# Kernel optimization log

Measured on AMD Instinct MI355X. Metric: run time of the kernel, lower is better.

The kernel has to match this reference:

```python
"""Hybrid diffusion / flow-matching backbone over latent tokens with an un-noised context prefix.

Each of DEPTH layers: adaLN-modulated RMSNorm -> half-step SwiGLU FFN (x1/2) -> adaLN-modulated RMSNorm ->
one combined input projection whose columns are split into four parallel head groups
(GLA linear attention | Mamba-2 SSD | mLSTM matrix memory | S5 complex-diagonal SSM + GLU), every mixer
bidirectional (one scan per direction, summed) -> concatenation -> one output projection -> half-step SwiGLU FFN.
Context tokens use the same weights, are modulated by c_ctx, and read only context tokens; each latent scan
starts from its own direction's final context state. SSD and S5 scan the latent grid column-major, GLA and mLSTM
row-major. Final RMSNorm on the latent stream.

Inputs: x (BATCH, SEQ, D_MODEL); c (BATCH, D_MODEL); ctx (BATCH, CTX_LEN, D_MODEL); c_ctx (D_MODEL,);
per-layer weights stacked on a leading DEPTH axis. Output: (BATCH, SEQ, D_MODEL).
"""
import math, functools
import jax
import jax.numpy as jnp
from jax import lax
import numpy as np

D_MODEL = 1024
BATCH = 4
SEQ = 8192
DEPTH = 4

CTX_LEN = 256
GRID_W = 64
N_MIXERS = 4
GROUP_W = D_MODEL // N_MIXERS
D_MIX = N_MIXERS * GROUP_W
HEAD_DIM = 64
N_HEADS = GROUP_W // HEAD_DIM
CHUNK = 64
CONV_W = 3
EPS = 1e-6
D_FF = 2816
N_MOD = 9
GLA_RANK = 16
GLA_NORMALISER = 16.0
SSD_STATE = 64
SSD_GROUPS = 2
SSD_CONV_CH = GROUP_W + 2 * SSD_GROUPS * SSD_STATE
S5_CH = 16
S5_GROUPS = GROUP_W // S5_CH
S5_STATE = 64
GLA_COLS = 4 * GROUP_W + 2 * GLA_RANK
SSD_COLS = SSD_CONV_CH + GROUP_W + 2 * N_HEADS
MLSTM_COLS = 4 * GROUP_W + 4 * N_HEADS
S5_COLS = GROUP_W
IN_COLS = GLA_COLS + SSD_COLS + MLSTM_COLS + S5_COLS


def _rmsnorm(t, g):
    tf = t.astype(jnp.float32)
    return (tf * lax.rsqrt(jnp.mean(tf * tf, axis=-1, keepdims=True) + EPS)).astype(t.dtype) * g


def _modnorm(t, m, j, g):
    return _rmsnorm(t, g) * (1.0 + m[:, :, 3 * j + 1]) + m[:, :, 3 * j]


def _gated_add(t, m, j, y, weight):
    return t + (weight * m[:, :, 3 * j + 2] * y).astype(t.dtype)


def _swiglu(h, w_in, w_out):
    gate, up = jnp.split(h @ w_in, 2, axis=-1)
    return (jax.nn.silu(gate) * up) @ w_out


def _split(p, sizes):
    idx = [int(i) for i in np.cumsum(sizes)[:-1]]
    return jnp.split(p, idx, axis=-1)


def _heads(t, n=N_HEADS):
    b, l, _ = t.shape
    return t.reshape(b, l, n, -1).transpose(0, 2, 1, 3)


def _merge(t):
    b, h, l, d = t.shape
    return t.transpose(0, 2, 1, 3).reshape(b, l, h * d)


def _head_rmsnorm(o, g):
    o = o * lax.rsqrt(jnp.mean(o * o, axis=-1, keepdims=True) + EPS)
    return _merge(o) * g


def _dwconv(t, w, bias):
    y = lax.conv_general_dilated(t, w.astype(t.dtype)[:, None, :], window_strides=(1,), padding='SAME',
                                 dimension_numbers=('NWC', 'WIO', 'NWC'), feature_group_count=t.shape[-1])
    return y + bias


def _to_col_major(t, rows):
    b, l, ch = t.shape
    return t.reshape(b, rows, GRID_W, ch).transpose(0, 2, 1, 3).reshape(b, l, ch)


def _to_row_major(t, rows):
    b, l, ch = t.shape
    return t.reshape(b, GRID_W, rows, ch).transpose(0, 2, 1, 3).reshape(b, l, ch)


def _to_chunks(t):
    b, h, l = t.shape[:3]
    return jnp.moveaxis(t.reshape((b, h, l // CHUNK, CHUNK) + t.shape[3:]), 2, 0)


def _from_chunks(t):
    t = jnp.moveaxis(t, 0, 2)
    return t.reshape(t.shape[:2] + (-1,) + t.shape[4:])


def _causal_mask():
    return jnp.tril(jnp.ones((CHUNK, CHUNK), dtype=bool))


def _flip_time(t, reverse):
    return jnp.flip(t, axis=2) if reverse else t


def _bidirectional(runs, ctx_ins, lat_ins):
    """runs[d](inputs, state0) -> (out, final_state); inputs/outputs have time on axis 2.
    Direction d scans the context from a zero state, then the latent sequence from that final context state."""
    out_c, out_l = [], []
    for d in range(2):
        rev = d == 1
        oc, state = runs[d](tuple(_flip_time(t, rev) for t in ctx_ins[d]), None)
        ol, _ = runs[d](tuple(_flip_time(t, rev) for t in lat_ins[d]), state)
        out_c.append(_flip_time(oc, rev))
        out_l.append(_flip_time(ol, rev))
    return out_c[0] + out_c[1], out_l[0] + out_l[1]


def _gla_run(inp, state):
    q, k, v, g = inp
    if state is None:
        state = jnp.zeros(q.shape[:2] + (q.shape[-1], v.shape[-1]), jnp.float32)
    mask = _causal_mask()

    def step(s, blk):
        qc, kc, vc, gc = blk
        b = jnp.cumsum(gc, axis=2)
        q_t = qc * jnp.exp(b)
        att = jnp.where(mask, jnp.einsum('bhtd,bhsd->bhts', q_t, kc * jnp.exp(-b)), 0.0)
        o = jnp.einsum('bhts,bhsv->bhtv', att, vc) + jnp.einsum('bhtd,bhdv->bhtv', q_t, s)
        b_last = b[:, :, -1:, :]
        s = jnp.exp(b_last[:, :, 0])[..., None] * s + jnp.einsum('bhsd,bhsv->bhdv', kc * jnp.exp(b_last - b), vc)
        return s, o

    s, o = lax.scan(step, state, tuple(_to_chunks(t) for t in inp))
    return _from_chunks(o), s


def _gla_mixer(pc, px, w_lr2, b_lr2, g_out):
    def prep(p):
        q, k, v, r, lr_f, lr_b = _split(p, [GROUP_W, GROUP_W, GROUP_W, GROUP_W, GLA_RANK, GLA_RANK])
        q = _heads(q) * HEAD_DIM ** -0.5
        k, v = _heads(k), _heads(v)
        ins = tuple((q, k, v, _heads(jax.nn.log_sigmoid(lr @ w_lr2[d] + b_lr2[d]) / GLA_NORMALISER))
                    for d, lr in enumerate((lr_f, lr_b)))
        return ins, r

    ins_c, r_c = prep(pc)
    ins_x, r_x = prep(px)
    o_c, o_x = _bidirectional((_gla_run, _gla_run), ins_c, ins_x)
    return (_head_rmsnorm(o_c, g_out) * jax.nn.silu(r_c), _head_rmsnorm(o_x, g_out) * jax.nn.silu(r_x))


def _ssd_run(inp, state):
    c_in, b_in, xdt, a = inp
    if state is None:
        state = jnp.zeros(b_in.shape[:2] + (b_in.shape[-1], xdt.shape[-1]), jnp.float32)
    mask = _causal_mask()

    def step(s, blk):
        cc, bc, xc, ac = blk
        cum = jnp.cumsum(ac, axis=-1)
        decay = jnp.exp(jnp.where(mask, cum[..., :, None] - cum[..., None, :], -jnp.inf))
        scores = jnp.einsum('bhtn,bhsn->bhts', cc, bc) * decay
        y = (jnp.einsum('bhts,bhsp->bhtp', scores, xc)
             + jnp.exp(cum)[..., None] * jnp.einsum('bhtn,bhnp->bhtp', cc, s))
        w = jnp.exp(cum[..., -1:] - cum)[..., None]
        s = jnp.exp(cum[..., -1])[..., None, None] * s + jnp.einsum('bhsn,bhsp->bhnp', bc * w, xc)
        return s, y

    s, y = lax.scan(step, state, tuple(_to_chunks(t) for t in inp))
    return _from_chunks(y), s


def _ssd_mixer(pc, px, conv_w, conv_b, a_log, dt_bias, d_skip, g_out):
    hpg = N_HEADS // SSD_GROUPS
    neg_a = -jnp.exp(a_log.astype(jnp.float32))

    def prep(p):
        b, l, _ = p.shape
        xbc, z, dt = _split(p, [SSD_CONV_CH, GROUP_W, 2 * N_HEADS])
        xs, bm, cm = _split(jax.nn.silu(_dwconv(xbc, conv_w, conv_b)),
                            [GROUP_W, SSD_GROUPS * SSD_STATE, SSD_GROUPS * SSD_STATE])
        xs = _heads(xs)
        bm = jnp.repeat(_heads(bm, SSD_GROUPS), hpg, axis=1)
        cm = jnp.repeat(_heads(cm, SSD_GROUPS), hpg, axis=1)
        dt = jax.nn.softplus(dt.reshape(b, l, 2, N_HEADS) + dt_bias).transpose(2, 0, 3, 1)
        ins = tuple((cm, bm, xs * dt[d][..., None], dt[d] * neg_a[d][:, None]) for d in range(2))
        return ins, xs, z

    ins_c, xs_c, z_c = prep(pc)
    ins_x, xs_x, z_x = prep(px)
    o_c, o_x = _bidirectional((_ssd_run, _ssd_run), ins_c, ins_x)

    def out(o, xs, z):
        return _rmsnorm(_merge(o + d_skip[:, None, None] * xs) * jax.nn.silu(z), g_out)

    return out(o_c, xs_c, z_c), out(o_x, xs_x, z_x)


def _mlstm_run(inp, state):
    q, k, v, ig, lf = inp
    if state is None:
        bh = q.shape[:2]
        state = (jnp.zeros(bh + (q.shape[-1], v.shape[-1]), jnp.float32),
                 jnp.zeros(bh + (q.shape[-1],), jnp.float32),
                 jnp.zeros(bh, jnp.float32))
    mask = _causal_mask()

    def step(carry, blk):
        c_s, n_s, m_s = carry
        qc, kc, vc, ic, fc = blk
        f_cum = jnp.cumsum(fc, axis=-1)
        log_intra = jnp.where(mask, f_cum[..., :, None] - f_cum[..., None, :] + ic[..., None, :], -jnp.inf)
        log_inter = f_cum + m_s[..., None]
        m = jnp.maximum(log_inter, jnp.max(log_intra, axis=-1))
        w = jnp.einsum('bhtd,bhsd->bhts', qc, kc) * jnp.exp(log_intra - m[..., None])
        w_inter = jnp.exp(log_inter - m)
        num = jnp.einsum('bhts,bhsv->bhtv', w, vc) + w_inter[..., None] * jnp.einsum('bhtd,bhdv->bhtv', qc, c_s)
        den = jnp.sum(w, axis=-1) + w_inter * jnp.einsum('bhtd,bhd->bht', qc, n_s)
        h = num / jnp.maximum(jnp.abs(den), jnp.exp(-m))[..., None]
        m_new = m[..., -1]
        decay = jnp.exp(f_cum[..., -1] + m_s - m_new)
        k_w = kc * jnp.exp(f_cum[..., -1:] - f_cum + ic - m_new[..., None])[..., None]
        c_s = decay[..., None, None] * c_s + jnp.einsum('bhsd,bhsv->bhdv', k_w, vc)
        n_s = decay[..., None] * n_s + jnp.sum(k_w, axis=2)
        return (c_s, n_s, m_new), h

    final, h = lax.scan(step, state, tuple(_to_chunks(t) for t in inp))
    return _from_chunks(h), final


def _mlstm_mixer(pc, px, conv_w, conv_b, gate_bias, g_out):
    def prep(p):
        b, l, _ = p.shape
        qk, v, o, gates = _split(p, [2 * GROUP_W, GROUP_W, GROUP_W, 4 * N_HEADS])
        q, k = jnp.split(jax.nn.silu(_dwconv(qk, conv_w, conv_b)), 2, axis=-1)
        q, k, v = _heads(q), _heads(k) * HEAD_DIM ** -0.5, _heads(v)
        g = (gates.reshape(b, l, 2, 2, N_HEADS) + gate_bias).transpose(2, 3, 0, 4, 1)
        ins = tuple((q, k, v, g[d, 0], jax.nn.log_sigmoid(g[d, 1])) for d in range(2))
        return ins, o

    ins_c, o_c = prep(pc)
    ins_x, o_x = prep(px)
    h_c, h_x = _bidirectional((_mlstm_run, _mlstm_run), ins_c, ins_x)
    return (_head_rmsnorm(h_c, g_out) * jax.nn.sigmoid(o_c), _head_rmsnorm(h_x, g_out) * jax.nn.sigmoid(o_x))


def _s5_discretise(a_re, a_im, log_step, b_re, b_im):
    a_re = jnp.minimum(a_re.astype(jnp.float32), -1e-4)
    a_im = a_im.astype(jnp.float32)
    b_re, b_im = b_re.astype(jnp.float32), b_im.astype(jnp.float32)
    step = jnp.exp(log_step.astype(jnp.float32))[:, None]
    mag = jnp.exp(a_re * step)
    abar_re, abar_im = mag * jnp.cos(a_im * step), mag * jnp.sin(a_im * step)
    den = a_re * a_re + a_im * a_im
    nr, ni = abar_re - 1.0, abar_im
    coef_re = (nr * a_re + ni * a_im) / den
    coef_im = (ni * a_re - nr * a_im) / den
    bbar_re = coef_re[..., None] * b_re - coef_im[..., None] * b_im
    bbar_im = coef_re[..., None] * b_im + coef_im[..., None] * b_re
    return abar_re, abar_im, bbar_re, bbar_im


def _complex_linear_combine(e1, e2):
    ar1, ai1, br1, bi1 = e1
    ar2, ai2, br2, bi2 = e2
    return (ar2 * ar1 - ai2 * ai1, ar2 * ai1 + ai2 * ar1,
            ar2 * br1 - ai2 * bi1 + br2, ar2 * bi1 + ai2 * br1 + bi2)


def _s5_run(abar_re, abar_im, bbar_re, bbar_im, c_re, c_im, inp, state):
    (u,) = inp
    bu_re = jnp.einsum('bglj,gnj->bgln', u, bbar_re)
    bu_im = jnp.einsum('bglj,gnj->bgln', u, bbar_im)
    if state is not None:
        h_re0, h_im0 = state
        bu_re = bu_re.at[:, :, 0].add(abar_re * h_re0 - abar_im * h_im0)
        bu_im = bu_im.at[:, :, 0].add(abar_re * h_im0 + abar_im * h_re0)
    shape = (1, abar_re.shape[0], u.shape[2], abar_re.shape[1])
    a_re = jnp.broadcast_to(abar_re[None, :, None, :], shape)
    a_im = jnp.broadcast_to(abar_im[None, :, None, :], shape)
    _, _, h_re, h_im = lax.associative_scan(_complex_linear_combine, (a_re, a_im, bu_re, bu_im), axis=2)
    y = jnp.einsum('bgln,gjn->bglj', h_re, c_re) - jnp.einsum('bgln,gjn->bglj', h_im, c_im)
    return y, (h_re[:, :, -1], h_im[:, :, -1])


def _s5_mixer(pc, px, a_re, a_im, log_step, b_re, b_im, c_re, c_im, d_skip, w_glu, b_glu):
    c_re, c_im = c_re.astype(jnp.float32), c_im.astype(jnp.float32)
    runs = tuple(functools.partial(_s5_run, *_s5_discretise(a_re[d], a_im[d], log_step[d], b_re, b_im), c_re, c_im)
                 for d in range(2))

    def groups(p):
        b, l, _ = p.shape
        return (p.reshape(b, l, S5_GROUPS, S5_CH).transpose(0, 2, 1, 3),)

    u_c, u_x = groups(pc), groups(px)
    y_c, y_x = _bidirectional(runs, (u_c, u_c), (u_x, u_x))

    def out(y, p):
        b, _, l, _ = y.shape
        y = y.transpose(0, 2, 1, 3).reshape(b, l, GROUP_W) + d_skip * p
        g = jax.nn.gelu(y)
        return g * jax.nn.sigmoid(g @ w_glu + b_glu)

    return out(y_c, pc), out(y_x, px)


def _token_mixing(hc, hx, rows, w_in, gla_w_lr2, gla_b_lr2, gla_g_norm, ssd_conv_w, ssd_conv_b, ssd_a_log,
                  ssd_dt_bias, ssd_d, ssd_g_norm, ml_conv_w, ml_conv_b, ml_gate_bias, ml_g_norm, s5_a_re, s5_a_im,
                  s5_log_step, s5_b_re, s5_b_im, s5_c_re, s5_c_im, s5_d, s5_w_glu, s5_b_glu):
    sizes = [GLA_COLS, SSD_COLS, MLSTM_COLS, S5_COLS]
    gla_c, ssd_c, ml_c, s5_c = _split((hc @ w_in).astype(jnp.float32), sizes)
    gla_x, ssd_x, ml_x, s5_x = _split((hx @ w_in).astype(jnp.float32), sizes)
    a_c, a_x = _gla_mixer(gla_c, gla_x, gla_w_lr2, gla_b_lr2, gla_g_norm)
    b_c, b_x = _ssd_mixer(ssd_c, _to_col_major(ssd_x, rows), ssd_conv_w, ssd_conv_b, ssd_a_log, ssd_dt_bias,
                          ssd_d, ssd_g_norm)
    m_c, m_x = _mlstm_mixer(ml_c, ml_x, ml_conv_w, ml_conv_b, ml_gate_bias, ml_g_norm)
    d_c, d_x = _s5_mixer(s5_c, _to_col_major(s5_x, rows), s5_a_re, s5_a_im, s5_log_step, s5_b_re, s5_b_im,
                         s5_c_re, s5_c_im, s5_d, s5_w_glu, s5_b_glu)
    out_c = jnp.concatenate([a_c, b_c, m_c, d_c], axis=-1)
    out_x = jnp.concatenate([a_x, _to_row_major(b_x, rows), m_x, _to_row_major(d_x, rows)], axis=-1)
    return out_c, out_x


def setup_inputs(seed: int = 0) -> dict:
    key = jax.random.key(seed)
    ks = iter(jax.random.split(key, 48))
    f32 = jnp.float32
    L, D = DEPTH, D_MODEL

    def nrm(shape, scale):
        return jax.random.normal(next(ks), shape, f32) * scale

    def gain(shape):
        return 1.0 + nrm(shape, 0.02)

    def log_uniform(shape, lo, hi):
        return jax.random.uniform(next(ks), shape, f32, math.log(lo), math.log(hi))

    ssd_dt = jnp.exp(log_uniform((L, 2, N_HEADS), 1e-3, 1e-1))
    ml_gate_bias = jnp.stack([nrm((L, 2, N_HEADS), 0.1),
                              jnp.linspace(3.0, 6.0, N_HEADS, dtype=f32) + nrm((L, 2, N_HEADS), 0.1)], axis=2)
    return {
        'x': nrm((BATCH, SEQ, D), 1.0),
        'c': nrm((BATCH, D), 1.0),
        'ctx': nrm((BATCH, CTX_LEN, D), 1.0),
        'c_ctx': nrm((D,), 1.0),
        'w_mod': nrm((L, D, N_MOD * D), 0.5 * D ** -0.5),
        'b_mod': nrm((L, N_MOD * D), 0.02),
        'g_norm': gain((L, 3, D)),
        'ffn_w_in': nrm((L, 2, D, 2 * D_FF), D ** -0.5),
        'ffn_w_out': nrm((L, 2, D_FF, D), D_FF ** -0.5),
        'w_in': nrm((L, D, IN_COLS), D ** -0.5),
        'w_out': nrm((L, D_MIX, D), D_MIX ** -0.5),
        'gla_w_lr2': nrm((L, 2, GLA_RANK, GROUP_W), GLA_RANK ** -0.5),
        'gla_b_lr2': 1.0 + nrm((L, 2, GROUP_W), 0.1),
        'gla_g_norm': gain((L, GROUP_W)),
        'ssd_conv_w': nrm((L, CONV_W, SSD_CONV_CH), CONV_W ** -0.5),
        'ssd_conv_b': nrm((L, SSD_CONV_CH), 0.02),
        'ssd_a_log': jnp.log(jax.random.uniform(next(ks), (L, 2, N_HEADS), f32, 1.0, 16.0)),
        'ssd_dt_bias': ssd_dt + jnp.log(-jnp.expm1(-ssd_dt)),
        'ssd_d': gain((L, N_HEADS)),
        'ssd_g_norm': gain((L, GROUP_W)),
        'ml_conv_w': nrm((L, CONV_W, 2 * GROUP_W), CONV_W ** -0.5),
        'ml_conv_b': nrm((L, 2 * GROUP_W), 0.02),
        'ml_gate_bias': ml_gate_bias,
        'ml_g_norm': gain((L, GROUP_W)),
        's5_a_re': -0.5 + nrm((L, 2, S5_GROUPS, S5_STATE), 0.01),
        's5_a_im': jnp.pi * jnp.arange(S5_STATE, dtype=f32) + nrm((L, 2, S5_GROUPS, S5_STATE), 0.01),
        's5_log_step': log_uniform((L, 2, S5_GROUPS), 1e-3, 1e-1),
        's5_b_re': nrm((L, S5_GROUPS, S5_STATE, S5_CH), (2 * S5_CH) ** -0.5),
        's5_b_im': nrm((L, S5_GROUPS, S5_STATE, S5_CH), (2 * S5_CH) ** -0.5),
        's5_c_re': nrm((L, S5_GROUPS, S5_CH, S5_STATE), (2 * S5_STATE) ** -0.5),
        's5_c_im': nrm((L, S5_GROUPS, S5_CH, S5_STATE), (2 * S5_STATE) ** -0.5),
        's5_d': nrm((L, GROUP_W), 1.0),
        's5_w_glu': nrm((L, GROUP_W, GROUP_W), GROUP_W ** -0.5),
        's5_b_glu': nrm((L, GROUP_W), 0.02),
        'g_final': gain((D,)),
    }


def reference(x, c, ctx, c_ctx, w_mod, b_mod, g_norm, ffn_w_in, ffn_w_out, w_in, w_out, gla_w_lr2, gla_b_lr2,
              gla_g_norm, ssd_conv_w, ssd_conv_b, ssd_a_log, ssd_dt_bias, ssd_d, ssd_g_norm, ml_conv_w, ml_conv_b,
              ml_gate_bias, ml_g_norm, s5_a_re, s5_a_im, s5_log_step, s5_b_re, s5_b_im, s5_c_re, s5_c_im, s5_d,
              s5_w_glu, s5_b_glu, g_final):
    bsz = x.shape[0]
    rows = x.shape[1] // GRID_W
    for l in range(DEPTH):
        last = l == DEPTH - 1
        m_x = (jax.nn.silu(c) @ w_mod[l] + b_mod[l]).reshape(bsz, 1, N_MOD, D_MODEL)
        m_c = (jax.nn.silu(c_ctx) @ w_mod[l] + b_mod[l]).reshape(1, 1, N_MOD, D_MODEL)
        x = _gated_add(x, m_x, 0, _swiglu(_modnorm(x, m_x, 0, g_norm[l, 0]), ffn_w_in[l, 0], ffn_w_out[l, 0]), 0.5)
        ctx = _gated_add(ctx, m_c, 0, _swiglu(_modnorm(ctx, m_c, 0, g_norm[l, 0]), ffn_w_in[l, 0], ffn_w_out[l, 0]), 0.5)
        o_c, o_x = _token_mixing(
            _modnorm(ctx, m_c, 1, g_norm[l, 1]), _modnorm(x, m_x, 1, g_norm[l, 1]), rows, w_in[l],
            gla_w_lr2[l], gla_b_lr2[l], gla_g_norm[l], ssd_conv_w[l], ssd_conv_b[l], ssd_a_log[l], ssd_dt_bias[l],
            ssd_d[l], ssd_g_norm[l], ml_conv_w[l], ml_conv_b[l], ml_gate_bias[l], ml_g_norm[l], s5_a_re[l],
            s5_a_im[l], s5_log_step[l], s5_b_re[l], s5_b_im[l], s5_c_re[l], s5_c_im[l], s5_d[l], s5_w_glu[l],
            s5_b_glu[l])
        x = _gated_add(x, m_x, 1, o_x @ w_out[l], 1.0)
        x = _gated_add(x, m_x, 2, _swiglu(_modnorm(x, m_x, 2, g_norm[l, 2]), ffn_w_in[l, 1], ffn_w_out[l, 1]), 0.5)
        if not last:
            ctx = _gated_add(ctx, m_c, 1, o_c @ w_out[l], 1.0)
            ctx = _gated_add(ctx, m_c, 2, _swiglu(_modnorm(ctx, m_c, 2, g_norm[l, 2]), ffn_w_in[l, 1], ffn_w_out[l, 1]), 0.5)
    return _rmsnorm(x, g_final)
```

## Files before the change

### kernel.hip

```cpp
#include <hip/hip_runtime.h>
#include <hip/hip_cooperative_groups.h>
#include <cstdio>
namespace cg = cooperative_groups;

#define LAS __attribute__((address_space(3)))
typedef unsigned short bf16_t;
typedef short bf16x8 __attribute__((ext_vector_type(8)));
typedef float f32x4 __attribute__((ext_vector_type(4)));
typedef unsigned u32x4 __attribute__((ext_vector_type(4)));
typedef unsigned u32x2 __attribute__((ext_vector_type(2)));
typedef LAS unsigned char* lds_t;

constexpr int DM = 1024, NB = 4, SEQ = 8192, DEPTH = 4, CTXL = 256;
constexpr int NLAT = NB * SEQ, NCTX = NB * CTXL, NT = NLAT + NCTX;
constexpr int DFF = 2816, NIN = 3128, NINP = 3328;
constexpr int GLA_Q = 0, GLA_K = 256, GLA_V = 512, GLA_R = 768;
constexpr int SSD_X = 1056, SSD_B = 1312, SSD_C = 1440, SSD_Z = 1568;
constexpr int ML_Q = 1832, ML_V = 2344, ML_O = 2600;
constexpr int S50 = 2872;
constexpr int PGW = 96;
constexpr float EPS = 1e-6f;

constexpr size_t SZ_WFI = (size_t)DEPTH * 2 * 5632 * 1024 * 2;
constexpr size_t SZ_WFO = (size_t)DEPTH * 2 * 1024 * 2816 * 2;
constexpr size_t SZ_WIN = (size_t)DEPTH * NINP * 1024 * 2;
constexpr size_t SZ_WOUT = (size_t)DEPTH * 1024 * 1024 * 2;
constexpr size_t SZ_WGLU = (size_t)DEPTH * 256 * 256 * 2;
constexpr size_t SZ_MODS = (size_t)DEPTH * 5 * 9216 * 4;
constexpr size_t SZ_CTXX = (size_t)NCTX * 1024 * 4;
constexpr size_t SZ_H = (size_t)NT * 1024 * 2;
constexpr size_t SZ_PB = (size_t)NT * NINP * 2;
constexpr size_t SZ_PG = (size_t)NT * PGW * 4;
constexpr size_t SZ_GB = (size_t)NT * 256 * 2;
constexpr size_t WS_WFI = 0;
constexpr size_t WS_WFO = WS_WFI + SZ_WFI;
constexpr size_t WS_WIN = WS_WFO + SZ_WFO;
constexpr size_t WS_WOUT = WS_WIN + SZ_WIN;
constexpr size_t WS_WGLU = WS_WOUT + SZ_WOUT;
constexpr size_t WS_MODS = WS_WGLU + SZ_WGLU;
constexpr size_t WS_CTXX = WS_MODS + SZ_MODS;
constexpr size_t WS_H = WS_CTXX + SZ_CTXX;
constexpr size_t WS_H2 = WS_H + SZ_H;
constexpr size_t WS_PB = WS_H2 + SZ_H;
constexpr size_t WS_PG = WS_PB + SZ_PB;
constexpr size_t WS_GB = WS_PG + SZ_PG;
constexpr size_t WS_BAR = WS_GB + SZ_GB;
constexpr size_t SZ_BAR = 16384;
constexpr size_t WS_SLAB = WS_BAR + SZ_BAR;
constexpr size_t SZ_SLAB = (size_t)11 * NCTX * 1024 * 4;
constexpr size_t WS_END = WS_SLAB + SZ_SLAB;

struct Params {
    const float* in[35];
    float* out;
    unsigned char* ws;
};
typedef const __attribute__((address_space(4))) Params* cparams_t;
#define CPR const __attribute__((address_space(4))) Params&
__device__ __forceinline__ cparams_t getP() { cparams_t p = (cparams_t)__builtin_amdgcn_kernarg_segment_ptr(); asm volatile("" : "+s"(p)); return p; }
enum { I_X = 0, I_C, I_CTX, I_CCTX, I_WMOD, I_BMOD, I_GNORM, I_FFNWIN, I_FFNWOUT, I_WIN, I_WOUT, I_GLAW, I_GLAB, I_GLAG,
       I_SSDCW, I_SSDCB, I_SSDALOG, I_SSDDTB, I_SSDD, I_SSDG, I_MLCW, I_MLCB, I_MLGB, I_MLG, I_S5ARE, I_S5AIM, I_S5LS,
       I_S5BRE, I_S5BIM, I_S5CRE, I_S5CIM, I_S5D, I_S5WGLU, I_S5BGLU, I_GFINAL };

__device__ __forceinline__ float bf2f(unsigned b) { return __uint_as_float(b << 16); }
typedef __bf16 bf16x2_t __attribute__((ext_vector_type(2)));
typedef float f32x2_t __attribute__((ext_vector_type(2)));
__device__ __forceinline__ unsigned cvt_pk_bf16(float lo, float hi) { const f32x2_t f = {lo, hi}; return __builtin_bit_cast(unsigned, __builtin_convertvector(f, bf16x2_t)); }
__device__ __forceinline__ bf16_t f2bf(float f) { return (bf16_t)(cvt_pk_bf16(f, 0.f) & 0xffffu); }
__device__ __forceinline__ float bflo(unsigned w) { return __uint_as_float(w << 16); }
__device__ __forceinline__ float bfhi(unsigned w) { return __uint_as_float(w & 0xffff0000u); }
__device__ __forceinline__ float sigmoidf_(float x) { return 1.0f / (1.0f + __expf(-x)); }
__device__ __forceinline__ float siluf_(float x) { return x * sigmoidf_(x); }
__device__ __forceinline__ float logsigf_(float x) { return fminf(x, 0.f) - __logf(1.0f + __expf(-fabsf(x))); }
__device__ __forceinline__ float softplusf_(float x) { return fmaxf(x, 0.f) + __logf(1.0f + __expf(-fabsf(x))); }
__device__ __forceinline__ float geluf_(float x) { const float u = 0.7978845608028654f * (x + 0.044715f * x * x * x); return x * sigmoidf_(2.0f * u); }

__device__ __forceinline__ int tok_row(int seg, int b, int p, bool colmajor) {
    if (seg == 0) return NLAT + b * CTXL + p;
    return b * SEQ + (colmajor ? ((p & 127) * 64 + (p >> 7)) : p);
}

__device__ __forceinline__ int opaque_tid() { int t = threadIdx.x; asm volatile("" : "+v"(t) :: "memory"); return t; }
__device__ __forceinline__ float shfl_idx(float v, int srclane) { return __int_as_float(__builtin_amdgcn_ds_bpermute(srclane << 2, __float_as_int(v))); }
template <bool TRANS, int KSTEPS, int SA, int SB, bool SAFE = false>
__device__ __forceinline__ void mma_tile(f32x4& acc, lds_t As, int arow0, lds_t Bs, int brow0, int fr, int fq) {
#pragma unroll
    for (int kk = 0; kk < KSTEPS; ++kk) {
        const bf16x8 a = *(const LAS bf16x8*)(As + (arow0 + fr) * SA + kk * 64 + fq * 16);
        const bf16x8 b = *(const LAS bf16x8*)(Bs + (brow0 + fr) * SB + kk * 64 + fq * 16);
        if (SAFE) asm volatile("s_waitcnt lgkmcnt(0)" ::: "memory");
        if (TRANS) acc = __builtin_amdgcn_mfma_f32_16x16x32_bf16(b, a, acc, 0, 0, 0);
        else acc = __builtin_amdgcn_mfma_f32_16x16x32_bf16(a, b, acc, 0, 0, 0);
    }
}
constexpr int LDT = 144;

namespace pg8 {
constexpr int BM = 256, BK = 64, HALF = 128, HTB = HALF * BK * 2, STAGE_BYTES = 8 * HTB, NXCD = 8, WGM = 8;
__device__ __forceinline__ int lds_byte(int r, int c) { const int st = (r >> 4) * 2 + (c >> 5), rr = r & 15, cc = c & 31, ob = rr * 64 + cc * 2; return st * 1024 + (ob ^ (((ob >> 9) & 1) << 5)); }
__device__ __forceinline__ void stage_rc(int b, int& R, int& C) { const int st = b / 1024, sb = b % 1024, swz = sb ^ (((sb >> 9) & 1) << 5); R = (st >> 1) * 16 + swz / 64; C = (st & 1) * 32 + (swz % 64) / 2; }
__device__ __forceinline__ int perm32(int rho) { const int n = rho >> 4, i = rho & 15; return 8 * (i >> 2) + 4 * n + (i & 3); }
struct Unit { int pm, pn, ks; };
struct Gemm { const bf16_t* A; const bf16_t* Bt; int M, N, K, lda, ldb; };
struct StaticOrder {
    int nM, nN, nwg, G, c;
    __device__ void init(int M, int N, int G_, int c_) { nM = M / BM; nN = N / BM; nwg = nM * nN; G = G_; c = c_; }
    __device__ bool next(int i, Unit& u) const {
        const long L = (long)i * G + c; if (L >= nwg) return false;
        int wgid = (int)L; { const int q = nwg / NXCD, r = nwg % NXCD, xcd = wgid % NXCD, off = wgid / NXCD; wgid = (xcd < r ? xcd * (q + 1) : r * (q + 1) + (xcd - r) * q) + off; }
        const int nig = WGM * nN, gid = wgid / nig, fm = gid * WGM, gsz = (nM - fm) < WGM ? (nM - fm) : WGM;
        u.pm = fm + ((wgid % nig) % gsz); u.pn = (wgid % nig) / gsz; u.ks = 0; return true;
    }
};
struct SplitKOrder {
    int nN, nks, n, G, c;
    __device__ void init(int M, int N, int nks_, int G_, int c_) { nN = N / BM; nks = nks_; n = (M / BM) * nN * nks; G = G_; c = c_; }
    __device__ bool next(int i, Unit& u) const { const long L = (long)i * G + c; if (L >= n) return false; const int l = (int)L; u.ks = l % nks; const int r = l / nks; u.pn = r % nN; u.pm = r / nN; return true; }
};
template <class Epi, class Sched>
__device__ __forceinline__ void gemm_phase(lds_t lds, const Gemm g, const Sched& S, const Epi& E) {
    const int tid = opaque_tid(), wid = __builtin_amdgcn_readfirstlane(tid >> 6), lane = tid & 63, wr = wid >> 2, wc = wid & 3, fr = lane & 15, fq = lane >> 4;
    const int K = g.K, nt = K / BK;
    unsigned voffA[2], voffB[2];
#pragma unroll
    for (int i = 0; i < 2; ++i) { int R, C; stage_rc(tid * 16 + i * 8192, R, C); const int Rb = Epi::PERM ? ((R & ~31) + perm32(R & 31)) : R;
        voffA[i] = (unsigned)(R * g.lda + C) * 2u; voffB[i] = (unsigned)(Rb * g.ldb + C) * 2u; }
    const size_t kstep = (size_t)(BK * 2);
    const size_t hstepA = (size_t)HALF * g.lda * 2, hstepB = (size_t)HALF * g.ldb * 2;
    const size_t tstepA = 2 * hstepA, tstepB = 2 * hstepB, kslice = (size_t)K * 2;
    const unsigned ldsw = (unsigned)wid * 1024u;
    const int aoff = lds_byte(wr * 64 + fr, fq * 8), boff = lds_byte(wc * 32 + fr, fq * 8);
#define PG8_SA(b, h) (((b) * 2 + (h)) * HTB)
#define PG8_SB(b, h) ((4 + (b) * 2 + (h)) * HTB)
#define PG8_STAGE(bufoff, gbase, voff) do { _Pragma("unroll") for (int _i = 0; _i < 2; ++_i) \
        __builtin_amdgcn_global_load_lds((const unsigned*)((const char*)(gbase) + (voff)[_i]), (LAS unsigned*)(lds + (bufoff) + ldsw + _i * 8192), 16, 0, 0); } while (0)
#define PG8_LDA(dst, b, h) do { _Pragma("unroll") for (int m = 0; m < 4; ++m) _Pragma("unroll") for (int k = 0; k < 2; ++k) dst[m][k] = *(const LAS bf16x8*)(lds + PG8_SA(b, h) + aoff + m * 2048 + k * 1024); } while (0)
#define PG8_LDB(dst, b, h) do { _Pragma("unroll") for (int n = 0; n < 2; ++n) _Pragma("unroll") for (int k = 0; k < 2; ++k) dst[n][k] = *(const LAS bf16x8*)(lds + PG8_SB(b, h) + boff + n * 2048 + k * 1024); } while (0)
#define PG8_MMA(ai, bj, At, Bt) do { __builtin_amdgcn_s_setprio(1); _Pragma("unroll") for (int m = 0; m < 4; ++m) _Pragma("unroll") for (int n = 0; n < 2; ++n) _Pragma("unroll") for (int k = 0; k < 2; ++k) \
        acc[ai][bj][m][n] = __builtin_amdgcn_mfma_f32_16x16x32_bf16(Bt[n][k], At[m][k], acc[ai][bj][m][n], 0, 0, 0); __builtin_amdgcn_s_setprio(0); } while (0)
#define PG8_WAIT_V(n) asm volatile("s_waitcnt vmcnt(" #n ")" ::: "memory")
#define PG8_WAIT_L(n) asm volatile("s_waitcnt lgkmcnt(" #n ")" ::: "memory")
#define PG8_BAR __builtin_amdgcn_s_barrier()
#define PG8_SCHED __builtin_amdgcn_sched_barrier(0)
    Unit cur, nxt; int ui = 0;
    if (!S.next(0, cur)) return;
    f32x4 acc[2][2][4][2];
#pragma unroll
    for (int a = 0; a < 2; ++a)
#pragma unroll
        for (int b = 0; b < 2; ++b)
#pragma unroll
            for (int m = 0; m < 4; ++m)
#pragma unroll
                for (int n = 0; n < 2; ++n) acc[a][b][m][n] = (f32x4){0.f, 0.f, 0.f, 0.f};
    bf16x8 At[4][2], B0[2][2], B1[2][2];
    const char* cA = (const char*)g.A + (size_t)cur.pm * tstepA + (size_t)cur.ks * kslice; const char* cB = (const char*)g.Bt + (size_t)cur.pn * tstepB + (size_t)cur.ks * kslice;
    PG8_STAGE(PG8_SB(0, 0), cB, voffB); PG8_STAGE(PG8_SA(0, 0), cA, voffA); PG8_STAGE(PG8_SB(0, 1), cB + hstepB, voffB); PG8_STAGE(PG8_SA(0, 1), cA + hstepA, voffA);
    if (wr == 1) PG8_BAR;
    PG8_WAIT_V(4); PG8_BAR;
    PG8_STAGE(PG8_SB(1, 0), cB + kstep, voffB); PG8_STAGE(PG8_SA(1, 0), cA + kstep, voffA); PG8_STAGE(PG8_SB(1, 1), cB + hstepB + kstep, voffB);
    PG8_WAIT_V(6); PG8_BAR;
    for (;;) {
        const bool has_next = S.next(ui + 1, nxt);
        const char* nA = has_next ? (const char*)g.A + (size_t)nxt.pm * tstepA + (size_t)nxt.ks * kslice : cA; const char* nB = has_next ? (const char*)g.Bt + (size_t)nxt.pn * tstepB + (size_t)nxt.ks * kslice : cB;
        for (int t = 0; t < nt; t += 2) {
            const bool last = (t == nt - 2);
            const char* a1 = cA + (size_t)(t + 1) * kstep;
            const char* a2 = last ? nA : cA + (size_t)(t + 2) * kstep; const char* b2 = last ? nB : cB + (size_t)(t + 2) * kstep;
            const char* a3 = a2 + kstep; const char* b3 = b2 + kstep;
            PG8_LDB(B0, 0, 0); PG8_SCHED; PG8_LDA(At, 0, 0); PG8_STAGE(PG8_SA(1, 1), a1 + hstepA, voffA);
            PG8_WAIT_L(8); PG8_BAR; PG8_WAIT_L(0); PG8_MMA(0, 0, At, B0); PG8_BAR; PG8_SCHED;
            PG8_LDB(B1, 0, 1); PG8_STAGE(PG8_SB(0, 0), b2, voffB);
            PG8_BAR; PG8_WAIT_L(0); PG8_MMA(0, 1, At, B1); PG8_BAR;
            PG8_LDA(At, 0, 1); PG8_STAGE(PG8_SA(0, 0), a2, voffA);
            PG8_BAR; PG8_WAIT_L(0); PG8_MMA(1, 0, At, B0); PG8_BAR; PG8_SCHED;
            PG8_STAGE(PG8_SB(0, 1), b2 + hstepB, voffB);
            PG8_WAIT_V(6); PG8_BAR; PG8_MMA(1, 1, At, B1); PG8_BAR;
            PG8_LDB(B0, 1, 0); PG8_SCHED; PG8_LDA(At, 1, 0); PG8_STAGE(PG8_SA(0, 1), a2 + hstepA, voffA);
            PG8_WAIT_L(8); PG8_BAR; PG8_WAIT_L(0); PG8_MMA(0, 0, At, B0); PG8_BAR; PG8_SCHED;
            PG8_LDB(B1, 1, 1); PG8_STAGE(PG8_SB(1, 0), b3, voffB);
            PG8_BAR; PG8_WAIT_L(0); PG8_MMA(0, 1, At, B1); PG8_BAR;
            PG8_LDA(At, 1, 1); PG8_STAGE(PG8_SA(1, 0), a3, voffA);
            PG8_BAR; PG8_WAIT_L(0); PG8_MMA(1, 0, At, B0); PG8_BAR; PG8_SCHED;
            PG8_STAGE(PG8_SB(1, 1), b3 + hstepB, voffB);
            PG8_WAIT_V(6); PG8_BAR; PG8_MMA(1, 1, At, B1); PG8_BAR;
        }
        { const int t2 = opaque_tid(); E(acc, cur, wr, wc, t2 & 15, (t2 & 63) >> 4); }
        if (!has_next) break;
#pragma unroll
        for (int a = 0; a < 2; ++a)
#pragma unroll
            for (int b = 0; b < 2; ++b)
#pragma unroll
                for (int m = 0; m < 4; ++m)
#pragma unroll
                    for (int n = 0; n < 2; ++n) acc[a][b][m][n] = (f32x4){0.f, 0.f, 0.f, 0.f};
        cur = nxt; cA = nA; cB = nB; ++ui;
    }
    PG8_WAIT_V(0);
    if (wr == 0) PG8_BAR;
    PG8_BAR;
#undef PG8_SA
#undef PG8_SB
#undef PG8_STAGE
#undef PG8_LDA
#undef PG8_LDB
#undef PG8_MMA
#undef PG8_WAIT_V
#undef PG8_WAIT_L
#undef PG8_BAR
#undef PG8_SCHED
}
}
using pg8::Unit;

struct EpiSwiGLU {
    static constexpr bool PERM = true;
    bf16_t* O;
    __device__ __forceinline__ void operator()(const f32x4 (&acc)[2][2][4][2], const Unit& u, int wr, int wc, int fr, int fq) const {
        const int row0 = u.pm * 256 + wr * 64 + fr, col0 = u.pn * 128 + wc * 32 + 8 * fq;
#pragma unroll
        for (int ai = 0; ai < 2; ++ai)
#pragma unroll
            for (int m = 0; m < 4; ++m) {
                bf16_t* rowp = O + (size_t)(row0 + ai * 128 + m * 16) * DFF + col0;
                const f32x4 g0 = acc[ai][0][m][0], g1 = acc[ai][0][m][1], u0 = acc[ai][1][m][0], u1 = acc[ai][1][m][1];
                u32x4 w;
                w.x = cvt_pk_bf16(siluf_(g0[0]) * u0[0], siluf_(g0[1]) * u0[1]);
                w.y = cvt_pk_bf16(siluf_(g0[2]) * u0[2], siluf_(g0[3]) * u0[3]);
                w.z = cvt_pk_bf16(siluf_(g1[0]) * u1[0], siluf_(g1[1]) * u1[1]);
                w.w = cvt_pk_bf16(siluf_(g1[2]) * u1[2], siluf_(g1[3]) * u1[3]);
                *(u32x4*)rowp = w;
                asm volatile("" ::: "memory");
            }
    }
};
struct EpiResid {
    static constexpr bool PERM = false;
    float* xlat; float* xctx; const float* gate_l; float coef;
    __device__ __forceinline__ void operator()(const f32x4 (&acc)[2][2][4][2], const Unit& u, int wr, int wc, int fr, int fq) const {
        float* base; int mod;
        if (u.pm < 128) { base = xlat + (size_t)u.pm * 256 * 1024; mod = u.pm >> 5; } else { base = xctx + (size_t)(u.pm - 128) * 256 * 1024; mod = 4; }
        const int col0 = u.pn * 256 + wc * 32 + 4 * fq;
        const float* gp = gate_l + mod * 9216 + col0;
        float* rbase = base + (size_t)(wr * 64 + fr) * 1024 + col0;
#pragma unroll
        for (int bj = 0; bj < 2; ++bj) {
            f32x4 xv[2][2][4];
#pragma unroll
            for (int n = 0; n < 2; ++n)
#pragma unroll
                for (int ai = 0; ai < 2; ++ai)
#pragma unroll
                    for (int m = 0; m < 4; ++m) xv[n][ai][m] = *(const f32x4*)(rbase + (size_t)(ai * 128 + m * 16) * 1024 + bj * 128 + n * 16);
            const f32x4 gv0 = *(const f32x4*)(gp + bj * 128) * coef, gv1 = *(const f32x4*)(gp + bj * 128 + 16) * coef;
#pragma unroll
            for (int n = 0; n < 2; ++n)
#pragma unroll
                for (int ai = 0; ai < 2; ++ai)
#pragma unroll
                    for (int m = 0; m < 4; ++m)
                        *(f32x4*)(rbase + (size_t)(ai * 128 + m * 16) * 1024 + bj * 128 + n * 16) = xv[n][ai][m] + (n == 0 ? gv0 : gv1) * acc[ai][bj][m][n];
            asm volatile("" ::: "memory");
        }
    }
};
struct EpiSlab {
    static constexpr bool PERM = false;
    float* slab;
    __device__ __forceinline__ void operator()(const f32x4 (&acc)[2][2][4][2], const Unit& u, int wr, int wc, int fr, int fq) const {
        float* base = slab + ((size_t)u.ks * NCTX + (size_t)u.pm * 256) * 1024;
        const int col0 = u.pn * 256 + wc * 32 + 4 * fq;
#pragma unroll
        for (int ai = 0; ai < 2; ++ai)
#pragma unroll
            for (int m = 0; m < 4; ++m) {
                float* rowp = base + (size_t)(wr * 64 + fr + ai * 128 + m * 16) * 1024 + col0;
#pragma unroll
                for (int bj = 0; bj < 2; ++bj)
#pragma unroll
                    for (int n = 0; n < 2; ++n) *(f32x4*)(rowp + bj * 128 + n * 16) = acc[ai][bj][m][n];
                asm volatile("" ::: "memory");
            }
    }
};
struct EpiInProj {
    static constexpr bool PERM = true;
    bf16_t* Pb; float* Pg;
    __device__ __forceinline__ void operator()(const f32x4 (&acc)[2][2][4][2], const Unit& u, int wr, int wc, int fr, int fq) const {
        const int row0 = u.pm * 256 + wr * 64 + fr;
#pragma unroll
        for (int bj = 0; bj < 2; ++bj) {
            const int c0 = u.pn * 256 + bj * 128 + wc * 32 + 8 * fq;
            int gi = -1;
            if (c0 >= 1024 && c0 < 1056) gi = c0 - 1024; else if (c0 >= 1824 && c0 < 1832) gi = 32 + c0 - 1824; else if (c0 >= 2856 && c0 < 2872) gi = 64 + c0 - 2856;
#pragma unroll
            for (int ai = 0; ai < 2; ++ai)
#pragma unroll
                for (int m = 0; m < 4; ++m) {
                    const size_t row = (size_t)(row0 + ai * 128 + m * 16);
                    const f32x4 v0 = acc[ai][bj][m][0], v1 = acc[ai][bj][m][1];
                    u32x4 w; w.x = cvt_pk_bf16(v0[0], v0[1]); w.y = cvt_pk_bf16(v0[2], v0[3]); w.z = cvt_pk_bf16(v1[0], v1[1]); w.w = cvt_pk_bf16(v1[2], v1[3]);
                    *(u32x4*)(Pb + row * NINP + c0) = w;
                    if (gi >= 0) { *(f32x4*)(Pg + row * PGW + gi) = v0; *(f32x4*)(Pg + row * PGW + gi + 4) = v1; }
                    asm volatile("" ::: "memory");
                }
        }
    }
};
struct EpiGLU {
    static constexpr bool PERM = true;
    const bf16_t* G; const float* bglu; bf16_t* O;
    __device__ __forceinline__ void operator()(const f32x4 (&acc)[2][2][4][2], const Unit& u, int wr, int wc, int fr, int fq) const {
        const int row0 = u.pm * 256 + wr * 64 + fr;
#pragma unroll
        for (int bj = 0; bj < 2; ++bj) {
            const int c0 = bj * 128 + wc * 32 + 8 * fq;
            const f32x4 bb0 = *(const f32x4*)(bglu + c0), bb1 = *(const f32x4*)(bglu + c0 + 4);
            u32x4 gw[2][4];
#pragma unroll
            for (int ai = 0; ai < 2; ++ai)
#pragma unroll
                for (int m = 0; m < 4; ++m) gw[ai][m] = *(const u32x4*)(G + (size_t)(row0 + ai * 128 + m * 16) * 256 + c0);
#pragma unroll
            for (int ai = 0; ai < 2; ++ai)
#pragma unroll
                for (int m = 0; m < 4; ++m) {
                    const size_t row = (size_t)(row0 + ai * 128 + m * 16);
                    const f32x4 v0 = acc[ai][bj][m][0] + bb0, v1 = acc[ai][bj][m][1] + bb1; const u32x4 g4 = gw[ai][m];
                    u32x4 w;
                    w.x = cvt_pk_bf16(bflo(g4.x) * sigmoidf_(v0[0]), bfhi(g4.x) * sigmoidf_(v0[1]));
                    w.y = cvt_pk_bf16(bflo(g4.y) * sigmoidf_(v0[2]), bfhi(g4.y) * sigmoidf_(v0[3]));
                    w.z = cvt_pk_bf16(bflo(g4.z) * sigmoidf_(v1[0]), bfhi(g4.z) * sigmoidf_(v1[1]));
                    w.w = cvt_pk_bf16(bflo(g4.w) * sigmoidf_(v1[2]), bfhi(g4.w) * sigmoidf_(v1[3]));
                    *(u32x4*)(O + row * 1024 + 768 + c0) = w;
                }
            asm volatile("" ::: "memory");
        }
    }
};

__device__ __forceinline__ void phase_mods(CPR P, lds_t lds) {
    const int tid = opaque_tid();
    LAS float* sc = (LAS float*)lds;
    LAS float* red = sc + 5120;
    const float* c = P.in[I_C]; const float* cc = P.in[I_CCTX]; const float* wmod = P.in[I_WMOD]; const float* bmod = P.in[I_BMOD];
    float* mods = (float*)(P.ws + WS_MODS);
    for (int i = tid; i < 5120; i += 512) { const int v = i >> 10, k = i & 1023; const float x = v < 4 ? c[v * 1024 + k] : cc[k]; sc[i] = siluf_(x); }
    __syncthreads();
    for (int item = blockIdx.x; item < 288; item += gridDim.x) {
        const int l = item / 72, col0 = (item % 72) * 128, c4 = (tid & 31) * 4, kg = tid >> 5;
        f32x4 acc[5];
#pragma unroll
        for (int v = 0; v < 5; ++v) acc[v] = (f32x4){0.f, 0.f, 0.f, 0.f};
        const float* wp = wmod + ((size_t)l * 1024 + kg * 64) * 9216 + col0 + c4;
#pragma unroll 8
        for (int kk = 0; kk < 64; ++kk) {
            const f32x4 w = *(const f32x4*)(wp + (size_t)kk * 9216);
#pragma unroll
            for (int v = 0; v < 5; ++v) { const float s = sc[v * 1024 + kg * 64 + kk]; acc[v] += w * s; }
        }
#pragma unroll
        for (int v = 0; v < 5; ++v) *(LAS f32x4*)(red + (kg * 5 + v) * 128 + c4) = acc[v];
        __syncthreads();
        for (int o = tid; o < 640; o += 512) {
            const int v = o >> 7, cx = o & 127; float s = 0.f;
#pragma unroll
            for (int k2 = 0; k2 < 16; ++k2) s += red[(k2 * 5 + v) * 128 + cx];
            mods[(size_t)(l * 5 + v) * 9216 + col0 + cx] = s + bmod[l * 9216 + col0 + cx];
        }
        __syncthreads();
    }
}

__device__ __forceinline__ void conv_tile(const float* src, int src_ld, int col0, int ncv, int k0, bf16_t* dst, int dst_ld, int drow0, LAS float* tile) {
    const int tid = opaque_tid();
    { const int r = tid >> 4, c4 = (tid & 15) * 4;
#pragma unroll
      for (int i = 0; i < 2; ++i) { const int k = r + 32 * i; f32x4 v = (f32x4){0.f, 0.f, 0.f, 0.f};
          if (c4 < ncv) v = *(const f32x4*)(src + (size_t)(k0 + k) * src_ld + col0 + c4);
          tile[k * 65 + c4 + 0] = v[0]; tile[k * 65 + c4 + 1] = v[1]; tile[k * 65 + c4 + 2] = v[2]; tile[k * 65 + c4 + 3] = v[3]; } }
    __syncthreads();
    { const int n = tid >> 3, k8 = (tid & 7) * 8; u32x4 w;
      w.x = cvt_pk_bf16(tile[(k8 + 0) * 65 + n], tile[(k8 + 1) * 65 + n]); w.y = cvt_pk_bf16(tile[(k8 + 2) * 65 + n], tile[(k8 + 3) * 65 + n]);
      w.z = cvt_pk_bf16(tile[(k8 + 4) * 65 + n], tile[(k8 + 5) * 65 + n]); w.w = cvt_pk_bf16(tile[(k8 + 6) * 65 + n], tile[(k8 + 7) * 65 + n]);
      *(u32x4*)(dst + (size_t)(drow0 + n) * dst_ld + k0 + k8) = w; }
    __syncthreads();
}
__device__ __forceinline__ void phase_convert(CPR P, lds_t lds, int l, int b0, int nb) {
    LAS float* tile = (LAS float*)lds;
    constexpr int PER_LAYER = 2 * 1408 + 2 * 704 + 832 + 256 + 16;
    for (int idx = (int)blockIdx.x - b0; idx < PER_LAYER; idx += nb) {
        int t = idx;
        if (t < 2816) {
            const int s = t / 1408; t %= 1408; const int rt = t >> 4, kt = t & 15, drow0 = rt * 64, t256 = drow0 >> 8, cc = drow0 & 255, j0 = t256 * 128 + (cc & 127);
            const int scol = (cc < 128) ? j0 : DFF + j0;
            conv_tile(P.in[I_FFNWIN] + (size_t)(l * 2 + s) * 1024 * 5632, 5632, scol, 64, kt * 64, (bf16_t*)(P.ws + WS_WFI) + (size_t)(l * 2 + s) * 5632 * 1024, 1024, drow0, tile);
        } else if (t < 4224) {
            t -= 2816; const int s = t / 704; t %= 704; const int rt = t / 44, kt = t % 44;
            conv_tile(P.in[I_FFNWOUT] + (size_t)(l * 2 + s) * DFF * 1024, 1024, rt * 64, 64, kt * 64, (bf16_t*)(P.ws + WS_WFO) + (size_t)(l * 2 + s) * 1024 * DFF, DFF, rt * 64, tile);
        } else if (t < 5056) {
            t -= 4224; const int rt = t >> 4, kt = t & 15;
            conv_tile(P.in[I_WIN] + (size_t)l * 1024 * NIN, NIN, rt * 64, NIN - rt * 64, kt * 64, (bf16_t*)(P.ws + WS_WIN) + (size_t)l * NINP * 1024, 1024, rt * 64, tile);
        } else if (t < 5312) {
            t -= 5056; const int rt = t >> 4, kt = t & 15;
            conv_tile(P.in[I_WOUT] + (size_t)l * 1024 * 1024, 1024, rt * 64, 64, kt * 64, (bf16_t*)(P.ws + WS_WOUT) + (size_t)l * 1024 * 1024, 1024, rt * 64, tile);
        } else {
            t -= 5312; const int rt = t >> 2, kt = t & 3;
            conv_tile(P.in[I_S5WGLU] + (size_t)l * 256 * 256, 256, rt * 64, 64, kt * 64, (bf16_t*)(P.ws + WS_WGLU) + (size_t)l * 256 * 256, 256, rt * 64, tile);
        }
    }
}

template <int CTRL> __device__ __forceinline__ float dpp_mov(float x) { return __int_as_float(__builtin_amdgcn_update_dpp(0, __float_as_int(x), CTRL, 0xf, 0xf, false)); }
__device__ __forceinline__ float wave_scan_add(float x, int lane) {
    const int rl = lane & 15; float t;
    t = dpp_mov<0x111>(x) + x; if (rl >= 1) x = t;
    t = dpp_mov<0x112>(x) + x; if (rl >= 2) x = t;
    t = dpp_mov<0x114>(x) + x; if (rl >= 4) x = t;
    t = dpp_mov<0x118>(x) + x; if (rl >= 8) x = t;
    t = dpp_mov<0x142>(x) + x; if ((lane & 31) >= 16) x = t;
    t = dpp_mov<0x143>(x) + x; if (lane >= 32) x = t;
    return x;
}
__device__ __forceinline__ float wave_scan_max(float x, int lane) {
    const int rl = lane & 15; float t;
    t = fmaxf(dpp_mov<0x111>(x), x); if (rl >= 1) x = t;
    t = fmaxf(dpp_mov<0x112>(x), x); if (rl >= 2) x = t;
    t = fmaxf(dpp_mov<0x114>(x), x); if (rl >= 4) x = t;
    t = fmaxf(dpp_mov<0x118>(x), x); if (rl >= 8) x = t;
    t = fmaxf(dpp_mov<0x142>(x), x); if ((lane & 31) >= 16) x = t;
    t = fmaxf(dpp_mov<0x143>(x), x); if (lane >= 32) x = t;
    return x;
}

__device__ __forceinline__ float row16_sum(float s) { s += dpp_mov<0xB1>(s); s += dpp_mov<0x4E>(s); s += dpp_mov<0x124>(s); s += dpp_mov<0x128>(s); return s; }
__device__ __forceinline__ float wave_sum(float s) { s = row16_sum(s);
    const int si = __float_as_int(s);
    return __int_as_float(__builtin_amdgcn_readlane(si, 0)) + __int_as_float(__builtin_amdgcn_readlane(si, 16)) + __int_as_float(__builtin_amdgcn_readlane(si, 32)) + __int_as_float(__builtin_amdgcn_readlane(si, 48)); }

__device__ __forceinline__ void phase_modnorm(CPR P, int l, int j, bool first) {
    const int jp = (j + 2) % 3, lp = (j == 0) ? l - 1 : l, nks = first ? 0 : (jp == 1 ? 4 : 11); const float coefp = (jp == 1) ? 1.0f : 0.5f;
    const float* slab = (const float*)(P.ws + WS_SLAB);
    const float* gatep = (const float*)(P.ws + WS_MODS) + (size_t)(lp < 0 ? 0 : lp) * 5 * 9216 + 4 * 9216 + (3 * jp + 2) * 1024;
    const int tid_ = opaque_tid(); const int lane = tid_ & 63, wid = tid_ >> 6;
    const float* mods_l = (const float*)(P.ws + WS_MODS) + (size_t)l * 5 * 9216;
    const float* gn = P.in[I_GNORM] + (size_t)(l * 3 + j) * 1024;
    float* xctx = (float*)(P.ws + WS_CTXX);
    bf16_t* H = (bf16_t*)(P.ws + WS_H);
    const float* xlat_src = first ? P.in[I_X] : P.out; const float* xctx_src = first ? P.in[I_CTX] : xctx;
    f32x4 gv[4], sh[4], scl[4], xn[4];
#pragma unroll
    for (int i = 0; i < 4; ++i) { gv[i] = *(const f32x4*)(gn + lane * 4 + 256 * i); sh[i] = gv[i]; scl[i] = gv[i]; xn[i] = gv[i]; }
    const int stride = gridDim.x * 8; int row = blockIdx.x * 8 + wid; int curmod = -1;
#define MN_LOAD(r_) do { const float* s_ = ((r_) < NLAT) ? xlat_src + (size_t)(r_) * 1024 : xctx_src + (size_t)((r_) - NLAT) * 1024; \
        _Pragma("unroll") for (int i_ = 0; i_ < 4; ++i_) xn[i_] = *(const f32x4*)(s_ + lane * 4 + 256 * i_); } while (0)
    if (row < NT) MN_LOAD(row);
    for (; row < NT; row += stride) {
        float* dst; int mod;
        if (row < NLAT) { dst = P.out + (size_t)row * 1024; mod = row >> 13; } else { dst = xctx + (size_t)(row - NLAT) * 1024; mod = 4; }
        f32x4 xv[4];
#pragma unroll
        for (int i = 0; i < 4; ++i) xv[i] = xn[i];
        if (row + stride < NT) MN_LOAD(row + stride);
        if (row >= NLAT && nks > 0) {
#pragma unroll
            for (int i = 0; i < 4; ++i) {
                f32x4 s = (f32x4){0.f, 0.f, 0.f, 0.f};
                for (int ks = 0; ks < nks; ++ks) s += *(const f32x4*)(slab + ((size_t)ks * NCTX + (row - NLAT)) * 1024 + lane * 4 + 256 * i);
                xv[i] += *(const f32x4*)(gatep + lane * 4 + 256 * i) * coefp * s;
                *(f32x4*)(dst + lane * 4 + 256 * i) = xv[i];
            }
        }
        float ss = 0.f;
#pragma unroll
        for (int i = 0; i < 4; ++i) ss += xv[i][0] * xv[i][0] + xv[i][1] * xv[i][1] + xv[i][2] * xv[i][2] + xv[i][3] * xv[i][3];
        if (first) {
#pragma unroll
            for (int i = 0; i < 4; ++i) *(f32x4*)(dst + lane * 4 + 256 * i) = xv[i];
        }
        if (mod != curmod) {
            const float* mp = mods_l + (size_t)mod * 9216 + (3 * j) * 1024;
#pragma unroll
            for (int i = 0; i < 4; ++i) { sh[i] = *(const f32x4*)(mp + lane * 4 + 256 * i); scl[i] = *(const f32x4*)(mp + 1024 + lane * 4 + 256 * i) + 1.0f; }
            curmod = mod;
        }
        const float rstd = rsqrtf(wave_sum(ss) * (1.0f / 1024.0f) + EPS);
#pragma unroll
        for (int i = 0; i < 4; ++i) {
            const f32x4 hv = xv[i] * rstd * gv[i] * scl[i] + sh[i];
            u32x2 w; w.x = cvt_pk_bf16(hv[0], hv[1]); w.y = cvt_pk_bf16(hv[2], hv[3]);
            *(u32x2*)(H + (size_t)row * 1024 + lane * 4 + 256 * i) = w;
        }
    }
#undef MN_LOAD
}
__device__ __forceinline__ void phase_final(CPR P) {
    const int tid_ = opaque_tid(); const int lane = tid_ & 63, wid = tid_ >> 6;
    const float* gn = P.in[I_GFINAL];
    f32x4 gv[4];
#pragma unroll
    for (int i = 0; i < 4; ++i) gv[i] = *(const f32x4*)(gn + lane * 4 + 256 * i);
    for (int row = blockIdx.x * 8 + wid; row < NLAT; row += gridDim.x * 8) {
        float* p = P.out + (size_t)row * 1024;
        f32x4 xv[4]; float ss = 0.f;
#pragma unroll
        for (int i = 0; i < 4; ++i) { xv[i] = *(const f32x4*)(p + lane * 4 + 256 * i); ss += xv[i][0] * xv[i][0] + xv[i][1] * xv[i][1] + xv[i][2] * xv[i][2] + xv[i][3] * xv[i][3]; }
        const float rstd = rsqrtf(wave_sum(ss) * (1.0f / 1024.0f) + EPS);
#pragma unroll
        for (int i = 0; i < 4; ++i) *(f32x4*)(p + lane * 4 + 256 * i) = xv[i] * rstd * gv[i];
    }
}

__device__ __forceinline__ void scan_gla(CPR P, int l, int b, int h, int dir, lds_t lds) {
    const int tid = opaque_tid(), lane = tid & 63, wid = tid >> 6, fr = lane & 15, fq = lane >> 4;
    const bf16_t* PB = (const bf16_t*)(P.ws + WS_PB); const float* PG = (const float*)(P.ws + WS_PG);
    bf16_t* OUT = (bf16_t*)(P.ws + (dir ? WS_H2 : WS_H));
    lds_t QR = lds, KR = lds + 9216, VT = lds + 18432, QT = lds + 27648, KT = lds + 36864, KWT = lds + 46080, ATT = lds + 55296, ST = lds + 64512;
    LAS float* LR = (LAS float*)(lds + 73728); LAS float* TOT = (LAS float*)(lds + 77824); LAS float* DEC = (LAS float*)(lds + 79872);
    const int d = tid & 63, o = tid >> 6;
    float wreg[16];
#pragma unroll
    for (int r = 0; r < 16; ++r) wreg[r] = P.in[I_GLAW][(size_t)((l * 2 + dir) * 16 + r) * 256 + h * 64 + d];
    const float bias = P.in[I_GLAB][(l * 2 + dir) * 256 + h * 64 + d];
    for (int i = tid; i < 9216 / 4; i += 512) ((LAS unsigned*)ST)[i] = 0u;
    f32x4 sacc[2] = {(f32x4){0.f, 0.f, 0.f, 0.f}, (f32x4){0.f, 0.f, 0.f, 0.f}};
    const int tm = wid >> 1, tn0 = (wid & 1) * 2;
    __syncthreads();
    u32x4 q8, k8, v8; f32x4 lr4 = (f32x4){0.f, 0.f, 0.f, 0.f};
#define GLA_ISSUE(cc_) do { const int sg_ = (cc_) >= 4, c_ = sg_ ? (cc_) - 4 : (cc_), L_ = sg_ ? SEQ : CTXL; const int t_ = tid >> 3, c8_ = tid & 7; const int lp_ = c_ * 64 + t_, p_ = dir ? (L_ - 1 - lp_) : lp_; \
        const bf16_t* pr_ = PB + (size_t)tok_row(sg_, b, p_, false) * NINP + h * 64 + c8_ * 8; \
        q8 = *(const u32x4*)(pr_ + GLA_Q); k8 = *(const u32x4*)(pr_ + GLA_K); v8 = *(const u32x4*)(pr_ + GLA_V); \
        { const int t2_ = (tid & 255) >> 2, r4_ = tid & 3; const int lp2_ = c_ * 64 + t2_, p2_ = dir ? (L_ - 1 - lp2_) : lp2_; \
            lr4 = *(const f32x4*)(PG + (size_t)tok_row(sg_, b, p2_, false) * PGW + dir * 16 + r4_ * 4); } } while (0)
    constexpr int D_GA = 80384, D_LR = 108032 - 73728;
#define GLA_STAGE(pp_) do { lds_t QRp_ = QR + (pp_) * D_GA; lds_t KRp_ = KR + (pp_) * D_GA; lds_t VTp_ = VT + (pp_) * D_GA; LAS float* LRp_ = LR + (pp_) * (D_LR / 4); \
        asm volatile("s_waitcnt vmcnt(0)" ::: "memory"); \
        { const int t_ = tid >> 3, c8_ = tid & 7; \
          *(LAS u32x4*)(QRp_ + t_ * LDT + c8_ * 16) = q8; *(LAS u32x4*)(KRp_ + t_ * LDT + c8_ * 16) = k8; \
          _Pragma("unroll") for (int i_ = 0; i_ < 4; ++i_) { *(LAS bf16_t*)(VTp_ + (c8_ * 8 + 2 * i_) * LDT + t_ * 2) = (bf16_t)(v8[i_] & 0xffffu); *(LAS bf16_t*)(VTp_ + (c8_ * 8 + 2 * i_ + 1) * LDT + t_ * 2) = (bf16_t)(v8[i_] >> 16); } \
          if (tid < 256) { const int t2_ = tid >> 2, r4_ = tid & 3; *(LAS f32x4*)(LRp_ + t2_ * 16 + r4_ * 4) = lr4; } } } while (0)
    GLA_ISSUE(0);
    GLA_STAGE(0);
    GLA_ISSUE(1);
    __syncthreads();
#pragma unroll 1
    for (int cc = 0; cc < 132; ++cc) {
        {
            const int seg = cc >= 4, c = seg ? cc - 4 : cc, L = seg ? SEQ : CTXL; const int pb = cc & 1;
            lds_t QRc = QR + pb * D_GA; lds_t KRc = KR + pb * D_GA; lds_t VTc = VT + pb * D_GA; LAS float* LRc = LR + pb * (D_LR / 4);
            float bl[8]; float run = 0.f;
#pragma unroll
            for (int i = 0; i < 8; ++i) {
                const int t = o * 8 + i; float dot = bias;
#pragma unroll
                for (int r4 = 0; r4 < 4; ++r4) { const f32x4 x = *(const LAS f32x4*)(LRc + t * 16 + r4 * 4); dot += x[0] * wreg[4 * r4] + x[1] * wreg[4 * r4 + 1] + x[2] * wreg[4 * r4 + 2] + x[3] * wreg[4 * r4 + 3]; }
                run += logsigf_(dot) * (1.0f / 16.0f); bl[i] = run;
            }
            TOT[o * 64 + d] = run;
            __syncthreads();
            {
                float pre = 0.f, tot = 0.f;
#pragma unroll
                for (int o2 = 0; o2 < 8; ++o2) { const float v = TOT[o2 * 64 + d]; if (o2 < o) pre += v; tot += v; }
                float kw[8]; const float et = __expf(tot);
#pragma unroll
                for (int i = 0; i < 8; ++i) {
                    const int t = o * 8 + i; const float bb = pre + bl[i]; const float enb = __expf(-bb);
                    const float qv = bf2f(*(const LAS bf16_t*)(QRc + t * LDT + d * 2)), kv = bf2f(*(const LAS bf16_t*)(KRc + t * LDT + d * 2));
                    *(LAS bf16_t*)(QT + t * LDT + d * 2) = f2bf(qv * 0.125f * __expf(bb));
                    *(LAS bf16_t*)(KT + t * LDT + d * 2) = f2bf(kv * enb);
                    kw[i] = kv * (et * enb);
                }
                u32x4 w; w.x = cvt_pk_bf16(kw[0], kw[1]); w.y = cvt_pk_bf16(kw[2], kw[3]); w.z = cvt_pk_bf16(kw[4], kw[5]); w.w = cvt_pk_bf16(kw[6], kw[7]);
                *(LAS u32x4*)(KWT + d * LDT + o * 16) = w;
                if (o == 0) DEC[d] = et;
            }
            __syncthreads();
            f32x4 oacc[2];
#pragma unroll
            for (int i = 0; i < 2; ++i) {
                const int tn = tn0 + i; f32x4 a = (f32x4){0.f, 0.f, 0.f, 0.f};
                mma_tile<true, 2, LDT, LDT>(a, QT, tm * 16, KT, tn * 16, fr, fq);
                const int t = tm * 16 + fr, s0 = tn * 16 + fq * 4;
#pragma unroll
                for (int jx = 0; jx < 4; ++jx) a[jx] = (s0 + jx <= t) ? a[jx] : 0.f;
                u32x2 w; w.x = cvt_pk_bf16(a[0], a[1]); w.y = cvt_pk_bf16(a[2], a[3]);
                *(LAS u32x2*)(ATT + t * LDT + s0 * 2) = w;
                oacc[i] = (f32x4){0.f, 0.f, 0.f, 0.f};
                mma_tile<true, 2, LDT, LDT>(oacc[i], QT, tm * 16, ST, tn * 16, fr, fq);
            }
            __syncthreads();
            {
                const int t = tm * 16 + fr; const int lp = c * 64 + t, p = dir ? (L - 1 - lp) : lp;
                bf16_t* orow = OUT + (size_t)tok_row(seg, b, p, false) * 1024 + 0 + h * 64;
#pragma unroll
                for (int i = 0; i < 2; ++i) {
                    const int tn = tn0 + i;
                    mma_tile<true, 2, LDT, LDT>(oacc[i], ATT, tm * 16, VTc, tn * 16, fr, fq);
                    u32x2 w; w.x = cvt_pk_bf16(oacc[i][0], oacc[i][1]); w.y = cvt_pk_bf16(oacc[i][2], oacc[i][3]);
                    *(u32x2*)(orow + tn * 16 + fq * 4) = w;
                }
                const f32x4 dv = *(const LAS f32x4*)(DEC + tm * 16 + fq * 4);
#pragma unroll
                for (int i = 0; i < 2; ++i) {
                    const int tn = tn0 + i;
                    sacc[i] *= dv;
                    mma_tile<false, 2, LDT, LDT>(sacc[i], KWT, tm * 16, VTc, tn * 16, fr, fq);
                    u32x2 w; w.x = cvt_pk_bf16(sacc[i][0], sacc[i][1]); w.y = cvt_pk_bf16(sacc[i][2], sacc[i][3]);
                    *(LAS u32x2*)(ST + (tn * 16 + fr) * LDT + (tm * 16 + fq * 4) * 2) = w;
                }
            }
            if (cc + 1 < 132) { GLA_STAGE(pb ^ 1); if (cc + 2 < 132) GLA_ISSUE(cc + 2); }
            __syncthreads();
        }
    }
}

__device__ __forceinline__ void scan_ssd(CPR P, int l, int b, int h, int dir, lds_t lds) {
    const int tid = opaque_tid(), lane = tid & 63, wid = tid >> 6, fr = lane & 15, fq = lane >> 4;
    const bf16_t* PB = (const bf16_t*)(P.ws + WS_PB); const float* PG = (const float*)(P.ws + WS_PG);
    bf16_t* OUT = (bf16_t*)(P.ws + (dir ? WS_H2 : WS_H));
    lds_t CM = lds, BM = lds + 9216, XT = lds + 18432, BWT = lds + 27648, SC = lds + 36864, ST = lds + 46080, XS = lds + 55296, RAW = lds + 64512;
    LAS float* CUM = (LAS float*)(lds + 90912); LAS float* DTV = (LAS float*)(lds + 91168); LAS float* EWV = (LAS float*)(lds + 91424);
    constexpr int RS = 400;
    const int d = tid & 63, o = tid >> 6, g2 = h >> 1;
    const float* cw = P.in[I_SSDCW] + (size_t)l * 3 * 512; const float* cb = P.in[I_SSDCB] + (size_t)l * 512;
    const int chv[3] = {h * 64 + d, 256 + g2 * 64 + d, 384 + g2 * 64 + d};
    float w0[3], w1[3], w2[3], wb[3];
#pragma unroll
    for (int g = 0; g < 3; ++g) { w0[g] = cw[(dir ? 2 : 0) * 512 + chv[g]]; w1[g] = cw[512 + chv[g]]; w2[g] = cw[(dir ? 0 : 2) * 512 + chv[g]]; wb[g] = cb[chv[g]]; }
    const float dtb = P.in[I_SSDDTB][(l * 2 + dir) * 4 + h], nega = -__expf(P.in[I_SSDALOG][(l * 2 + dir) * 4 + h]), dsk = P.in[I_SSDD][l * 4 + h]; const float dskv = dir == 0 ? dsk : 0.f;
    for (int i = tid; i < 9216 / 4; i += 512) ((LAS unsigned*)ST)[i] = 0u;
    f32x4 sacc[2] = {(f32x4){0.f, 0.f, 0.f, 0.f}, (f32x4){0.f, 0.f, 0.f, 0.f}};
    const int tm = wid >> 1, tn0 = (wid & 1) * 2;
    __syncthreads();
    u32x4 rw[4]; float dtraw = 0.f;
#define SSD_LD(dst_, lp_) do { int lpp_ = (lp_); lpp_ = lpp_ < 0 ? 0 : (lpp_ >= L_ ? L_ - 1 : lpp_); const int p_ = dir ? (L_ - 1 - lpp_) : lpp_; \
        const int col_ = cgp_ == 0 ? SSD_X + h * 64 : (cgp_ == 1 ? SSD_B + g2 * 64 : SSD_C + g2 * 64); dst_ = *(const u32x4*)(PB + (size_t)tok_row(sg_, b, p_, true) * NINP + col_ + c8_ * 8); } while (0)
#define SSD_ISSUE(cc_) do { const int sg_ = (cc_) >= 4, c_ = sg_ ? (cc_) - 4 : (cc_), L_ = sg_ ? SEQ : CTXL; \
        _Pragma("unroll") for (int k_ = 0; k_ < 3; ++k_) { const int idx_ = tid + 512 * k_; const int rr_ = idx_ / 24, rem_ = idx_ % 24, cgp_ = rem_ >> 3, c8_ = rem_ & 7; SSD_LD(rw[k_], c_ * 64 + rr_); } \
        { const int th_ = tid % 48; const int rr_ = th_ / 24, rem_ = th_ % 24, cgp_ = rem_ >> 3, c8_ = rem_ & 7; SSD_LD(rw[3], c_ * 64 + (rr_ ? 64 : -1)); } \
        { const int lp_ = c_ * 64 + lane, p_ = dir ? (L_ - 1 - lp_) : lp_; dtraw = PG[(size_t)tok_row(sg_, b, p_, true) * PGW + 32 + dir * 4 + h]; } } while (0)
    constexpr int D_SB = 91904 - 64512;
#define SSD_STAGE(cn_, pp_) do { const int sgS_ = (cn_) >= 4, cS_ = sgS_ ? (cn_) - 4 : (cn_), LS_ = sgS_ ? SEQ : CTXL; \
        lds_t RAWp_ = RAW + (pp_) * D_SB; LAS float* CUMp_ = CUM + (pp_) * (D_SB / 4); LAS float* DTVp_ = DTV + (pp_) * (D_SB / 4); LAS float* EWVp_ = EWV + (pp_) * (D_SB / 4); \
        asm volatile("s_waitcnt vmcnt(0)" ::: "memory"); \
        _Pragma("unroll") for (int k_ = 0; k_ < 3; ++k_) { const int idx_ = tid + 512 * k_; const int rr_ = idx_ / 24, rem_ = idx_ % 24, cgp_ = rem_ >> 3, c8_ = rem_ & 7; *(LAS u32x4*)(RAWp_ + (rr_ + 1) * RS + cgp_ * 128 + c8_ * 16) = rw[k_]; } \
        if (tid < 48) { const int rr_ = tid / 24, rem_ = tid % 24, cgp_ = rem_ >> 3, c8_ = rem_ & 7; const int lph_ = cS_ * 64 + (rr_ ? 64 : -1); \
            *(LAS u32x4*)(RAWp_ + (rr_ ? 65 : 0) * RS + cgp_ * 128 + c8_ * 16) = (lph_ >= 0 && lph_ < LS_) ? rw[3] : (u32x4){0u, 0u, 0u, 0u}; } \
        if (wid == 0) { const float dt_ = softplusf_(dtraw + dtb); const float cum_ = wave_scan_add(dt_ * nega, lane); DTVp_[lane] = dt_; CUMp_[lane] = cum_; \
            const float clv_ = __int_as_float(__builtin_amdgcn_readlane(__float_as_int(cum_), 63)); EWVp_[lane] = __expf(clv_ - cum_); } } while (0)
    SSD_ISSUE(0);
    SSD_STAGE(0, 0);
    SSD_ISSUE(1);
    __syncthreads();
#pragma unroll 1
    for (int cc = 0; cc < 132; ++cc) {
        {
            const int seg = cc >= 4, c = seg ? cc - 4 : cc, L = seg ? SEQ : CTXL; const int pb = cc & 1;
            lds_t RAWc = RAW + pb * D_SB; LAS float* CUMc = CUM + pb * (D_SB / 4); LAS float* DTVc = DTV + pb * (D_SB / 4); LAS float* EWVc = EWV + pb * (D_SB / 4);
            {
                float xt[8], bw[8];
#pragma unroll
                for (int g = 0; g < 3; ++g) {
                    float prev = bf2f(*(const LAS bf16_t*)(RAWc + (o * 8 + 0) * RS + g * 128 + d * 2)), cur = bf2f(*(const LAS bf16_t*)(RAWc + (o * 8 + 1) * RS + g * 128 + d * 2));
#pragma unroll
                    for (int i = 0; i < 8; ++i) {
                        const int t = o * 8 + i; const float nxt = bf2f(*(const LAS bf16_t*)(RAWc + (t + 2) * RS + g * 128 + d * 2)); const float dtv_ = DTVc[t], ewv_ = EWVc[t];
                        const float v = siluf_(w0[g] * prev + w1[g] * cur + w2[g] * nxt + wb[g]); prev = cur; cur = nxt;
                        if (g == 0) { *(LAS bf16_t*)(XS + t * LDT + d * 2) = f2bf(v); xt[i] = v * dtv_; }
                        else if (g == 1) { *(LAS bf16_t*)(BM + t * LDT + d * 2) = f2bf(v); bw[i] = v * ewv_; }
                        else { *(LAS bf16_t*)(CM + t * LDT + d * 2) = f2bf(v); }
                    }
                }
                u32x4 w; w.x = cvt_pk_bf16(xt[0], xt[1]); w.y = cvt_pk_bf16(xt[2], xt[3]); w.z = cvt_pk_bf16(xt[4], xt[5]); w.w = cvt_pk_bf16(xt[6], xt[7]);
                *(LAS u32x4*)(XT + d * LDT + o * 16) = w;
                w.x = cvt_pk_bf16(bw[0], bw[1]); w.y = cvt_pk_bf16(bw[2], bw[3]); w.z = cvt_pk_bf16(bw[4], bw[5]); w.w = cvt_pk_bf16(bw[6], bw[7]);
                *(LAS u32x4*)(BWT + d * LDT + o * 16) = w;
            }
            __syncthreads();
            f32x4 yacc[2];
            {
                const int t = tm * 16 + fr; const float ct = CUMc[t]; const float ect = __expf(ct);
#pragma unroll
                for (int i = 0; i < 2; ++i) {
                    const int tn = tn0 + i; f32x4 a = (f32x4){0.f, 0.f, 0.f, 0.f};
                    mma_tile<true, 2, LDT, LDT>(a, CM, tm * 16, BM, tn * 16, fr, fq);
                    const int s0 = tn * 16 + fq * 4; const f32x4 cs = *(const LAS f32x4*)(CUMc + s0);
#pragma unroll
                    for (int jx = 0; jx < 4; ++jx) a[jx] = (s0 + jx <= t) ? a[jx] * __expf(ct - cs[jx]) : 0.f;
                    u32x2 w; w.x = cvt_pk_bf16(a[0], a[1]); w.y = cvt_pk_bf16(a[2], a[3]);
                    *(LAS u32x2*)(SC + t * LDT + s0 * 2) = w;
                    yacc[i] = (f32x4){0.f, 0.f, 0.f, 0.f};
                    mma_tile<true, 2, LDT, LDT>(yacc[i], CM, tm * 16, ST, tn * 16, fr, fq);
                    yacc[i] *= ect;
                }
            }
            __syncthreads();
            {
                const int t = tm * 16 + fr; const int lp = c * 64 + t, p = dir ? (L - 1 - lp) : lp;
                bf16_t* orow = OUT + (size_t)tok_row(seg, b, p, true) * 1024 + 256 + h * 64;
#pragma unroll
                for (int i = 0; i < 2; ++i) {
                    const int tn = tn0 + i, p0 = tn * 16 + fq * 4;
                    mma_tile<true, 2, LDT, LDT>(yacc[i], SC, tm * 16, XT, tn * 16, fr, fq);
                    {
                        const u32x2 xs = *(const LAS u32x2*)(XS + t * LDT + p0 * 2);
                        yacc[i][0] += dskv * bflo(xs.x); yacc[i][1] += dskv * bfhi(xs.x); yacc[i][2] += dskv * bflo(xs.y); yacc[i][3] += dskv * bfhi(xs.y); }
                    u32x2 w; w.x = cvt_pk_bf16(yacc[i][0], yacc[i][1]); w.y = cvt_pk_bf16(yacc[i][2], yacc[i][3]);
                    *(u32x2*)(orow + p0) = w;
                }
                const float ecl_in = CUMc[63]; const float ecl = __expf(ecl_in);
#pragma unroll
                for (int i = 0; i < 2; ++i) {
                    const int tn = tn0 + i;
                    sacc[i] *= ecl;
                    mma_tile<false, 2, LDT, LDT>(sacc[i], BWT, tm * 16, XT, tn * 16, fr, fq);
                    u32x2 w; w.x = cvt_pk_bf16(sacc[i][0], sacc[i][1]); w.y = cvt_pk_bf16(sacc[i][2], sacc[i][3]);
                    *(LAS u32x2*)(ST + (tn * 16 + fr) * LDT + (tm * 16 + fq * 4) * 2) = w;
                }
            }
            if (cc + 1 < 132) { SSD_STAGE(cc + 1, pb ^ 1); if (cc + 2 < 132) SSD_ISSUE(cc + 2); }
            __syncthreads();
        }
    }
}

__device__ __forceinline__ void scan_mlstm(CPR P, int l, int b, int h, int dir, lds_t lds) {
    const int tid = opaque_tid(), lane = tid & 63, wid = tid >> 6, fr = lane & 15, fq = lane >> 4;
    const bf16_t* PB = (const bf16_t*)(P.ws + WS_PB); const float* PG = (const float*)(P.ws + WS_PG);
    bf16_t* OUT = (bf16_t*)(P.ws + (dir ? WS_H2 : WS_H));
    lds_t QM = lds, KM = lds + 9216, KWT = lds + 18432, WM = lds + 27648, VT = lds + 36864, CT = lds + 48384, RAW = lds + 59904;
    LAS float* FV = (LAS float*)(lds + 77856); LAS float* AV = (LAS float*)(lds + 78112); LAS float* MV = (LAS float*)(lds + 78368); LAS float* DEN = (LAS float*)(lds + 78624); LAS float* KWE = (LAS float*)(lds + 79648);
    constexpr int RS = 272;
    const int d = tid & 63, o = tid >> 6;
    const float* cw = P.in[I_MLCW] + (size_t)l * 3 * 512; const float* cb = P.in[I_MLCB] + (size_t)l * 512;
    const int chv[2] = {h * 64 + d, 256 + h * 64 + d};
    float w0[2], w1[2], w2[2], wb[2];
#pragma unroll
    for (int g = 0; g < 2; ++g) { w0[g] = cw[(dir ? 2 : 0) * 512 + chv[g]]; w1[g] = cw[512 + chv[g]]; w2[g] = cw[(dir ? 0 : 2) * 512 + chv[g]]; wb[g] = cb[chv[g]]; }
    const float gbi = P.in[I_MLGB][l * 16 + dir * 8 + h], gbf = P.in[I_MLGB][l * 16 + dir * 8 + 4 + h];
    for (int i = tid; i < 11520 / 4; i += 512) ((LAS unsigned*)CT)[i] = 0u;
    constexpr int D_VT = 80000 - 36864, D_RAW = 91520 - 59904, D_G = 31744;
    for (int i = tid; i < 16 * LDT / 4; i += 512) { const unsigned v = (i < LDT / 4) ? 0x3F803F80u : 0u; ((LAS unsigned*)(VT + 64 * LDT))[i] = v; ((LAS unsigned*)(VT + D_VT + 64 * LDT))[i] = v; }
    f32x4 cacc[3] = {(f32x4){0.f, 0.f, 0.f, 0.f}, (f32x4){0.f, 0.f, 0.f, 0.f}, (f32x4){0.f, 0.f, 0.f, 0.f}};
    float m_s = 0.f;
    const int tm = wid >> 1, tn0 = (wid & 1) * 2; const bool extra = (wid & 1) == 0;
    __syncthreads();
    u32x4 rw[3], v8; float graw_i = 0.f, graw_f = 0.f;
#define ML_LD(dst_, lp_) do { int lpp_ = (lp_); lpp_ = lpp_ < 0 ? 0 : (lpp_ >= L_ ? L_ - 1 : lpp_); const int p_ = dir ? (L_ - 1 - lpp_) : lpp_; \
        dst_ = *(const u32x4*)(PB + (size_t)tok_row(sg_, b, p_, false) * NINP + ML_Q + cgp_ * 256 + h * 64 + c8_ * 8); } while (0)
#define ML_ISSUE(cc_) do { const int sg_ = (cc_) >= 4, c_ = sg_ ? (cc_) - 4 : (cc_), L_ = sg_ ? SEQ : CTXL; \
        _Pragma("unroll") for (int k_ = 0; k_ < 2; ++k_) { const int idx_ = tid + 512 * k_; const int rr_ = idx_ >> 4, rem_ = idx_ & 15, cgp_ = rem_ >> 3, c8_ = rem_ & 7; ML_LD(rw[k_], c_ * 64 + rr_); } \
        { const int th_ = tid & 31; const int rr_ = th_ >> 4, rem_ = th_ & 15, cgp_ = rem_ >> 3, c8_ = rem_ & 7; ML_LD(rw[2], c_ * 64 + (rr_ ? 64 : -1)); } \
        { const int t_ = tid >> 3, c8_ = tid & 7; const int lp_ = c_ * 64 + t_, p_ = dir ? (L_ - 1 - lp_) : lp_; v8 = *(const u32x4*)(PB + (size_t)tok_row(sg_, b, p_, false) * NINP + ML_V + h * 64 + c8_ * 8); } \
        { const int lp_ = c_ * 64 + lane, p_ = dir ? (L_ - 1 - lp_) : lp_; const float* pg_ = PG + (size_t)tok_row(sg_, b, p_, false) * PGW + 64 + dir * 8 + h; graw_i = pg_[0]; graw_f = pg_[4]; } } while (0)
#define ML_STAGE(cn_, pp_) do { const int sgS_ = (cn_) >= 4, cS_ = sgS_ ? (cn_) - 4 : (cn_), LS_ = sgS_ ? SEQ : CTXL; \
        lds_t RAWp_ = RAW + (pp_) * D_RAW; lds_t VTp_ = VT + (pp_) * D_VT; LAS float* FVp_ = FV + (pp_) * (D_G / 4); LAS float* AVp_ = AV + (pp_) * (D_G / 4); LAS float* MVp_ = MV + (pp_) * (D_G / 4); LAS float* KWEp_ = KWE + (pp_) * (D_G / 4); \
        asm volatile("s_waitcnt vmcnt(0)" ::: "memory"); \
        _Pragma("unroll") for (int k_ = 0; k_ < 2; ++k_) { const int idx_ = tid + 512 * k_; const int rr_ = idx_ >> 4, rem_ = idx_ & 15, cgp_ = rem_ >> 3, c8_ = rem_ & 7; *(LAS u32x4*)(RAWp_ + (rr_ + 1) * RS + cgp_ * 128 + c8_ * 16) = rw[k_]; } \
        if (tid < 32) { const int rr_ = tid >> 4, rem_ = tid & 15, cgp_ = rem_ >> 3, c8_ = rem_ & 7; const int lph_ = cS_ * 64 + (rr_ ? 64 : -1); \
            *(LAS u32x4*)(RAWp_ + (rr_ ? 65 : 0) * RS + cgp_ * 128 + c8_ * 16) = (lph_ >= 0 && lph_ < LS_) ? rw[2] : (u32x4){0u, 0u, 0u, 0u}; } \
        { const int t_ = tid >> 3, c8_ = tid & 7; \
          _Pragma("unroll") for (int i_ = 0; i_ < 4; ++i_) { *(LAS bf16_t*)(VTp_ + (c8_ * 8 + 2 * i_) * LDT + t_ * 2) = (bf16_t)(v8[i_] & 0xffffu); *(LAS bf16_t*)(VTp_ + (c8_ * 8 + 2 * i_ + 1) * LDT + t_ * 2) = (bf16_t)(v8[i_] >> 16); } } \
        if (wid == 0) { const float ig_ = graw_i + gbi, lf_ = logsigf_(graw_f + gbf); \
            const float F_ = wave_scan_add(lf_, lane); const float a_ = ig_ - F_; const float M_ = fmaxf(wave_scan_max(a_, lane), m_s); \
            FVp_[lane] = F_; AVp_[lane] = a_; MVp_[lane] = M_; \
            const float m63_ = __int_as_float(__builtin_amdgcn_readlane(__float_as_int(M_), 63)); KWEp_[lane] = __expf(a_ - m63_); } } while (0)
    ML_ISSUE(0);
    ML_STAGE(0, 0);
    ML_ISSUE(1);
    __syncthreads();
#pragma unroll 1
    for (int cc = 0; cc < 132; ++cc) {
        {
            const int seg = cc >= 4, c = seg ? cc - 4 : cc, L = seg ? SEQ : CTXL; const int pb = cc & 1;
            lds_t RAWc = RAW + pb * D_RAW; lds_t VTc = VT + pb * D_VT; LAS float* FVc = FV + pb * (D_G / 4); LAS float* AVc = AV + pb * (D_G / 4); LAS float* MVc = MV + pb * (D_G / 4); LAS float* KWEc = KWE + pb * (D_G / 4);
            {
                float kw[8];
#pragma unroll
                for (int g = 0; g < 2; ++g) {
                    float prev = bf2f(*(const LAS bf16_t*)(RAWc + (o * 8 + 0) * RS + g * 128 + d * 2)), cur = bf2f(*(const LAS bf16_t*)(RAWc + (o * 8 + 1) * RS + g * 128 + d * 2));
#pragma unroll
                    for (int i = 0; i < 8; ++i) {
                        const int t = o * 8 + i; const float nxt = bf2f(*(const LAS bf16_t*)(RAWc + (t + 2) * RS + g * 128 + d * 2));
                        const float v = siluf_(w0[g] * prev + w1[g] * cur + w2[g] * nxt + wb[g]); prev = cur; cur = nxt;
                        if (g == 0) { *(LAS bf16_t*)(QM + t * LDT + d * 2) = f2bf(v); }
                        else { const float kk = v * 0.125f; *(LAS bf16_t*)(KM + t * LDT + d * 2) = f2bf(kk); kw[i] = kk * KWEc[t]; }
                    }
                }
                u32x4 w; w.x = cvt_pk_bf16(kw[0], kw[1]); w.y = cvt_pk_bf16(kw[2], kw[3]); w.z = cvt_pk_bf16(kw[4], kw[5]); w.w = cvt_pk_bf16(kw[6], kw[7]);
                *(LAS u32x4*)(KWT + d * LDT + o * 16) = w;
            }
            __syncthreads();
            f32x4 hacc[3];
            const int trow = tm * 16 + fr; const float Mt = MVc[trow];
            {
                const float winter = __expf(m_s - Mt);
#pragma unroll
                for (int i = 0; i < 2; ++i) {
                    const int tn = tn0 + i; f32x4 a = (f32x4){0.f, 0.f, 0.f, 0.f};
                    mma_tile<true, 2, LDT, LDT>(a, QM, tm * 16, KM, tn * 16, fr, fq);
                    const int s0 = tn * 16 + fq * 4; const f32x4 as = *(const LAS f32x4*)(AVc + s0);
#pragma unroll
                    for (int jx = 0; jx < 4; ++jx) a[jx] = (s0 + jx <= trow) ? a[jx] * __expf(as[jx] - Mt) : 0.f;
                    u32x2 w; w.x = cvt_pk_bf16(a[0], a[1]); w.y = cvt_pk_bf16(a[2], a[3]);
                    *(LAS u32x2*)(WM + trow * LDT + s0 * 2) = w;
                    hacc[i] = (f32x4){0.f, 0.f, 0.f, 0.f};
                    mma_tile<true, 2, LDT, LDT>(hacc[i], QM, tm * 16, CT, tn * 16, fr, fq);
                    hacc[i] *= winter;
                }
                hacc[2] = (f32x4){0.f, 0.f, 0.f, 0.f};
                if (extra) { mma_tile<true, 2, LDT, LDT>(hacc[2], QM, tm * 16, CT, 64, fr, fq); hacc[2] *= winter; }
            }
            __syncthreads();
#pragma unroll
            for (int i = 0; i < 2; ++i) mma_tile<true, 2, LDT, LDT>(hacc[i], WM, tm * 16, VTc, (tn0 + i) * 16, fr, fq);
            if (extra) { mma_tile<true, 2, LDT, LDT>(hacc[2], WM, tm * 16, VTc, 64, fr, fq); DEN[fq * 64 + trow] = hacc[2][0]; }
            __syncthreads();
            {
                const int lp = c * 64 + trow, p = dir ? (L - 1 - lp) : lp;
                bf16_t* orow = OUT + (size_t)tok_row(seg, b, p, false) * 1024 + 512 + h * 64;
                const float den = DEN[trow], mt = FVc[trow] + Mt; const float inv = 1.0f / fmaxf(fabsf(den), __expf(-mt));
#pragma unroll
                for (int i = 0; i < 2; ++i) {
                    u32x2 w; w.x = cvt_pk_bf16(hacc[i][0] * inv, hacc[i][1] * inv); w.y = cvt_pk_bf16(hacc[i][2] * inv, hacc[i][3] * inv);
                    *(u32x2*)(orow + (tn0 + i) * 16 + fq * 4) = w;
                }
                const float M63 = MVc[63]; const float decay = __expf(m_s - M63);
#pragma unroll
                for (int i = 0; i < 2; ++i) {
                    const int tn = tn0 + i;
                    cacc[i] *= decay;
                    mma_tile<false, 2, LDT, LDT>(cacc[i], KWT, tm * 16, VTc, tn * 16, fr, fq);
                    u32x2 w; w.x = cvt_pk_bf16(cacc[i][0], cacc[i][1]); w.y = cvt_pk_bf16(cacc[i][2], cacc[i][3]);
                    *(LAS u32x2*)(CT + (tn * 16 + fr) * LDT + (tm * 16 + fq * 4) * 2) = w;
                }
                if (extra) {
                    cacc[2] *= decay;
                    mma_tile<false, 2, LDT, LDT>(cacc[2], KWT, tm * 16, VTc, 64, fr, fq);
                    u32x2 w; w.x = cvt_pk_bf16(cacc[2][0], cacc[2][1]); w.y = cvt_pk_bf16(cacc[2][2], cacc[2][3]);
                    *(LAS u32x2*)(CT + (64 + fr) * LDT + (tm * 16 + fq * 4) * 2) = w;
                }
                m_s = FVc[63] + M63;
            }
            if (cc + 1 < 132) { ML_STAGE(cc + 1, pb ^ 1); if (cc + 2 < 132) ML_ISSUE(cc + 2); }
            __syncthreads();
        }
    }
}

__device__ __forceinline__ void scan_s5(CPR P, int l, int b, int g, int dir, lds_t lds) {
    const int tid = opaque_tid(), lane = tid & 63, wid = tid >> 6, fr = lane & 15, fq = lane >> 4;
    const bf16_t* PB = (const bf16_t*)(P.ws + WS_PB);
    bf16_t* OUT = (bf16_t*)(P.ws + (dir ? WS_H2 : WS_H));
    constexpr int US = 80, HS = 272;
    lds_t UA = lds, BB = lds + 5120, HB = lds + 49152, CB = lds + 66560;
    LAS float* BU = (LAS float*)(lds + 15360); LAS float* EO = (LAS float*)(lds + 70912);
    const int n = tid & 63, o = tid >> 6;
    const int pidx = ((l * 2 + dir) * 16 + g) * 64 + n;
    const float are = fminf(P.in[I_S5ARE][pidx], -1e-4f), aim = P.in[I_S5AIM][pidx], step = expf(P.in[I_S5LS][(l * 2 + dir) * 16 + g]);
    const float mag = expf(are * step), abr = mag * cosf(aim * step), abi = mag * sinf(aim * step);
    {
        const float den = are * are + aim * aim, nr = abr - 1.0f, ni = abi;
        const float cre = (nr * are + ni * aim) / den, cim = (ni * are - nr * aim) / den;
#pragma unroll
        for (int jj = 0; jj < 2; ++jj) {
            const int j = o * 2 + jj;
            const float bre = P.in[I_S5BRE][(size_t)((l * 16 + g) * 64 + n) * 16 + j], bim = P.in[I_S5BIM][(size_t)((l * 16 + g) * 64 + n) * 16 + j];
            *(LAS bf16_t*)(BB + n * US + j * 2) = f2bf(cre * bre - cim * bim);
            *(LAS bf16_t*)(BB + (64 + n) * US + j * 2) = f2bf(cre * bim + cim * bre);
            *(LAS bf16_t*)(BB + n * US + (16 + j) * 2) = 0; *(LAS bf16_t*)(BB + (64 + n) * US + (16 + j) * 2) = 0;
            *(LAS bf16_t*)(UA + n * US + (16 + j) * 2) = 0;
            const float cr = P.in[I_S5CRE][(size_t)((l * 16 + g) * 16 + j) * 64 + n], ci = P.in[I_S5CIM][(size_t)((l * 16 + g) * 16 + j) * 64 + n];
            *(LAS bf16_t*)(CB + j * HS + n * 2) = f2bf(cr); *(LAS bf16_t*)(CB + j * HS + (64 + n) * 2) = f2bf(-ci);
        }
    }
    float a8r = abr, a8i = abi;
#pragma unroll
    for (int s = 0; s < 3; ++s) { const float r2 = a8r * a8r - a8i * a8i, i2 = 2.0f * a8r * a8i; a8r = r2; a8i = i2; }
    float h0r = 0.f, h0i = 0.f;
    __syncthreads();
    u32x4 u8 = (u32x4){0u, 0u, 0u, 0u};
#define S5_ISSUE(cc_) do { { const int sg_ = (cc_) >= 4, c_ = sg_ ? (cc_) - 4 : (cc_), L_ = sg_ ? SEQ : CTXL; const int t_ = (tid & 127) >> 1, hf_ = tid & 1; const int lp_ = c_ * 64 + t_, p_ = dir ? (L_ - 1 - lp_) : lp_; \
        u8 = *(const u32x4*)(PB + (size_t)tok_row(sg_, b, p_, true) * NINP + S50 + g * 16 + hf_ * 8); } } while (0)
    S5_ISSUE(0);
#pragma unroll 1
    for (int cc = 0; cc < 132; ++cc) {
        {
            const int seg = cc >= 4, c = seg ? cc - 4 : cc, L = seg ? SEQ : CTXL;
            asm volatile("s_waitcnt vmcnt(0)" ::: "memory");
            if (tid < 128) { const int t = tid >> 1, hf = tid & 1; *(LAS u32x4*)(UA + t * US + hf * 16) = u8; }
            __syncthreads();
            if (cc + 1 < 132) S5_ISSUE(cc + 1);
            {   const int tm = wid >> 1;
#pragma unroll
                for (int i = 0; i < 4; ++i) { const int tn = (wid & 1) * 4 + i; f32x4 a = (f32x4){0.f, 0.f, 0.f, 0.f};
                    mma_tile<false, 1, US, US>(a, UA, tm * 16, BB, tn * 16, fr, fq);
#pragma unroll
                    for (int jx = 0; jx < 4; ++jx) BU[(tm * 16 + fq * 4 + jx) * 132 + tn * 16 + fr] = a[jx]; }
            }
            __syncthreads();
            float hr[8], hi[8];
            {   float r = 0.f, im = 0.f;
#pragma unroll
                for (int i = 0; i < 8; ++i) { const int t = o * 8 + i; const float br = BU[t * 132 + n], bi = BU[t * 132 + 64 + n];
                    const float nr = abr * r - abi * im + br, ni = abr * im + abi * r + bi; r = nr; im = ni; hr[i] = r; hi[i] = im; }
                EO[o * 128 + n] = r; EO[o * 128 + 64 + n] = im;
            }
            __syncthreads();
            {   float cr = h0r, ci = h0i, mr = 0.f, mi = 0.f;
#pragma unroll
                for (int o2 = 0; o2 < 8; ++o2) { if (o2 == o) { mr = cr; mi = ci; }
                    const float er = EO[o2 * 128 + n], ei = EO[o2 * 128 + 64 + n];
                    const float nr = a8r * cr - a8i * ci + er, ni = a8r * ci + a8i * cr + ei; cr = nr; ci = ni; }
                h0r = cr; h0i = ci;
                float pr = abr, pi = abi;
#pragma unroll
                for (int i = 0; i < 8; ++i) { const int t = o * 8 + i;
                    const float vr = hr[i] + pr * mr - pi * mi, vi = hi[i] + pr * mi + pi * mr;
                    *(LAS bf16_t*)(HB + t * HS + n * 2) = f2bf(vr); *(LAS bf16_t*)(HB + t * HS + (64 + n) * 2) = f2bf(vi);
                    const float qr = pr * abr - pi * abi, qi = pr * abi + pi * abr; pr = qr; pi = qi; }
            }
            __syncthreads();
            if (wid < 4) { const int tm = wid; f32x4 a = (f32x4){0.f, 0.f, 0.f, 0.f};
                mma_tile<true, 4, HS, HS>(a, HB, tm * 16, CB, 0, fr, fq);
                const int t = tm * 16 + fr; const int lp = c * 64 + t, p = dir ? (L - 1 - lp) : lp;
                u32x2 w; w.x = cvt_pk_bf16(a[0], a[1]); w.y = cvt_pk_bf16(a[2], a[3]);
                __hip_atomic_store((unsigned long long*)(OUT + (size_t)tok_row(seg, b, p, true) * 1024 + 768 + g * 16 + fq * 4), ((unsigned long long)w.y << 32) | w.x, __ATOMIC_RELAXED, __HIP_MEMORY_SCOPE_AGENT); }
        }
    }
    __syncthreads();
}

__device__ __forceinline__ void phase_mixers(CPR P, int l, lds_t lds) {
#pragma unroll 1
    for (int item = blockIdx.x; item < 224; item += gridDim.x) {
        if (item < 32) scan_gla(P, l, item >> 3, (item >> 1) & 3, item & 1, lds);
        else if (item < 64) { const int i = item - 32; scan_ssd(P, l, i >> 3, (i >> 1) & 3, i & 1, lds); }
        else if (item < 96) { const int i = item - 64; scan_mlstm(P, l, i >> 3, (i >> 1) & 3, i & 1, lds); }
        else { const int i = item - 96; scan_s5(P, l, i >> 5, (i >> 1) & 15, i & 1, lds); }
        __syncthreads();
    }
    if ((int)blockIdx.x >= 224 && l + 1 < DEPTH) phase_convert(P, lds, l + 1, 224, (int)gridDim.x - 224);
}

__device__ __forceinline__ void phase_post(CPR P, int l) {
    const int tid_ = opaque_tid(); const int lane = tid_ & 63, wid = tid_ >> 6, c4 = lane * 4;
    bf16_t* H = (bf16_t*)(P.ws + WS_H); const bf16_t* H2 = (const bf16_t*)(P.ws + WS_H2); const bf16_t* PB = (const bf16_t*)(P.ws + WS_PB);
    bf16_t* GB = (bf16_t*)(P.ws + WS_GB);
    const f32x4 gg = *(const f32x4*)(P.in[I_GLAG] + l * 256 + c4), gs = *(const f32x4*)(P.in[I_SSDG] + l * 256 + c4), gm = *(const f32x4*)(P.in[I_MLG] + l * 256 + c4), sd = *(const f32x4*)(P.in[I_S5D] + l * 256 + c4);
    for (int row = blockIdx.x * 8 + wid; row < NT; row += gridDim.x * 8) {
        bf16_t* hrow = H + (size_t)row * 1024; const bf16_t* orow = H2 + (size_t)row * 1024; const bf16_t* pr = PB + (size_t)row * NINP;
        u32x2 f[4], bk[4];
#pragma unroll
        for (int q = 0; q < 4; ++q) { f[q] = *(const u32x2*)(hrow + q * 256 + c4); bk[q] = *(const u32x2*)(orow + q * 256 + c4); }
        const u32x2 rr = *(const u32x2*)(pr + GLA_R + c4), zz = *(const u32x2*)(pr + SSD_Z + c4), oo = *(const u32x2*)(pr + ML_O + c4), pp = *(const u32x2*)(pr + S50 + c4);
        float v[4][4];
#pragma unroll
        for (int q = 0; q < 4; ++q) { v[q][0] = bflo(f[q].x) + bflo(bk[q].x); v[q][1] = bfhi(f[q].x) + bfhi(bk[q].x); v[q][2] = bflo(f[q].y) + bflo(bk[q].y); v[q][3] = bfhi(f[q].y) + bfhi(bk[q].y); }
        const float rv[4] = {bflo(rr.x), bfhi(rr.x), bflo(rr.y), bfhi(rr.y)}, zv[4] = {bflo(zz.x), bfhi(zz.x), bflo(zz.y), bfhi(zz.y)};
        const float ov[4] = {bflo(oo.x), bfhi(oo.x), bflo(oo.y), bfhi(oo.y)}, pv[4] = {bflo(pp.x), bfhi(pp.x), bflo(pp.y), bfhi(pp.y)};
        float ss = v[0][0] * v[0][0] + v[0][1] * v[0][1] + v[0][2] * v[0][2] + v[0][3] * v[0][3];
        ss = row16_sum(ss);
        float rs = rsqrtf(ss * (1.0f / 64.0f) + EPS);
        { u32x2 w; w.x = cvt_pk_bf16(v[0][0] * rs * gg[0] * siluf_(rv[0]), v[0][1] * rs * gg[1] * siluf_(rv[1])); w.y = cvt_pk_bf16(v[0][2] * rs * gg[2] * siluf_(rv[2]), v[0][3] * rs * gg[3] * siluf_(rv[3]));
          *(u32x2*)(hrow + c4) = w; }
        float y[4];
#pragma unroll
        for (int i = 0; i < 4; ++i) y[i] = v[1][i] * siluf_(zv[i]);
        ss = y[0] * y[0] + y[1] * y[1] + y[2] * y[2] + y[3] * y[3];
        ss = wave_sum(ss);
        rs = rsqrtf(ss * (1.0f / 256.0f) + EPS);
        { u32x2 w; w.x = cvt_pk_bf16(y[0] * rs * gs[0], y[1] * rs * gs[1]); w.y = cvt_pk_bf16(y[2] * rs * gs[2], y[3] * rs * gs[3]); *(u32x2*)(hrow + 256 + c4) = w; }
        ss = v[2][0] * v[2][0] + v[2][1] * v[2][1] + v[2][2] * v[2][2] + v[2][3] * v[2][3];
        ss = row16_sum(ss);
        rs = rsqrtf(ss * (1.0f / 64.0f) + EPS);
        { u32x2 w; w.x = cvt_pk_bf16(v[2][0] * rs * gm[0] * sigmoidf_(ov[0]), v[2][1] * rs * gm[1] * sigmoidf_(ov[1])); w.y = cvt_pk_bf16(v[2][2] * rs * gm[2] * sigmoidf_(ov[2]), v[2][3] * rs * gm[3] * sigmoidf_(ov[3]));
          *(u32x2*)(hrow + 512 + c4) = w; }
        { u32x2 w; w.x = cvt_pk_bf16(geluf_(v[3][0] + sd[0] * pv[0]), geluf_(v[3][1] + sd[1] * pv[1])); w.y = cvt_pk_bf16(geluf_(v[3][2] + sd[2] * pv[2]), geluf_(v[3][3] + sd[3] * pv[3]));
          *(u32x2*)(GB + (size_t)row * 256 + c4) = w; }
    }
}

#define XB_TMO      128
#define XB_XCNT(j)  (256  + 64 * (j))
#define XB_XSUB(j)  (1280 + 64 * (j))
#define XB_XGEN(j)  (2304 + 64 * (j))
#define XB_TOP      3328
#define XB_TOPGEN   3392
#define XCD_BAR_WORDS 3456
#define XB_SPIN_CAP (1u << 22)
__device__ __forceinline__ unsigned xb_ld(unsigned* p)              { return __hip_atomic_load(p, __ATOMIC_RELAXED, __HIP_MEMORY_SCOPE_AGENT); }
__device__ __forceinline__ unsigned xb_add(unsigned* p, unsigned v) { return __hip_atomic_fetch_add(p, v, __ATOMIC_RELAXED, __HIP_MEMORY_SCOPE_AGENT); }
__device__ __forceinline__ unsigned xb_xcc_id() { return (unsigned)__builtin_amdgcn_s_getreg((3 << 11) | 20) & 0xFu; }
#define XB_SPIN(cond, bar) do { unsigned _sp = 0; while (cond) { __builtin_amdgcn_s_sleep(1); \
    if ((++_sp & 255u) == 0u) { if (xb_ld(&(bar)[XB_TMO])) break; if (_sp > XB_SPIN_CAP) { atomicAdd(&(bar)[XB_TMO], 1u); break; } } } } while (0)
struct XcdBarrier { unsigned* bar; unsigned x; volatile LAS unsigned* st; };
__device__ __forceinline__ XcdBarrier xcd_barrier_post(unsigned* bar, volatile LAS unsigned* st) {
    XcdBarrier b; b.bar = bar; b.x = xb_xcc_id(); b.st = st;
    if (threadIdx.x == 0) (void)xb_add(&bar[XB_XCNT(b.x)], 1u);
    return b;
}
__device__ __forceinline__ void xcd_barrier_complete(unsigned* bar, unsigned x, unsigned& nloc, unsigned& nx) {
    const unsigned G = gridDim.x * gridDim.y * gridDim.z;
    unsigned sum, cnt, mine, sp = 0u;
    for (;;) {
        sum = 0u; cnt = 0u; mine = 0u;
#pragma unroll
        for (unsigned j = 0; j < 16; ++j) { const unsigned c = xb_ld(&bar[XB_XCNT(j)]); sum += c; cnt += (c > 0u) ? 1u : 0u; mine = (j == x) ? c : mine; }
        if (sum == G) break;
        __builtin_amdgcn_s_sleep(1);
        if ((++sp & 255u) == 0u) { if (xb_ld(&bar[XB_TMO])) break; if (sp > XB_SPIN_CAP) { atomicAdd(&bar[XB_TMO], 1u); break; } }
    }
    nloc = mine > 0u ? mine : 1u; nx = cnt > 0u ? cnt : 1u;
}
__device__ __forceinline__ void xcd_barrier(const XcdBarrier& b) {
    asm volatile("s_waitcnt vmcnt(0)" ::: "memory");
    __syncthreads();
    if (threadIdx.x == 0) {
        unsigned* bar = b.bar;
        __builtin_amdgcn_s_waitcnt(0);
        unsigned nloc = b.st[0], nx = b.st[1];
        if (nloc == 0u) { xcd_barrier_complete(bar, b.x, nloc, nx); b.st[0] = nloc; b.st[1] = nx; }
        const unsigned old = xb_add(&bar[XB_XSUB(b.x)], 1u);
        const unsigned gen = old / nloc;
        if (old + 1u == (gen + 1u) * nloc) {
            __builtin_amdgcn_fence(__ATOMIC_RELEASE, "agent");
            asm volatile("s_waitcnt vmcnt(0)" ::: "memory");
            const unsigned og = xb_add(&bar[XB_TOP], 1u);
            const unsigned tg = og / nx;
            if (og + 1u == (tg + 1u) * nx) xb_add(&bar[XB_TOPGEN], 1u);
            else XB_SPIN(xb_ld(&bar[XB_TOPGEN]) == tg, bar);
            __builtin_amdgcn_fence(__ATOMIC_ACQUIRE, "agent");
            xb_add(&bar[XB_XGEN(b.x)], 1u);
            asm volatile("s_waitcnt vmcnt(0)" ::: "memory");
        } else {
            XB_SPIN(xb_ld(&bar[XB_XGEN(b.x)]) == gen, bar);
            __builtin_amdgcn_fence(__ATOMIC_ACQUIRE, "agent");
            asm volatile("s_waitcnt vmcnt(0)" ::: "memory");
        }
    }
    __syncthreads();
}
__device__ __forceinline__ void gsync(cg::grid_group& grid) {
    asm volatile("s_waitcnt vmcnt(0) lgkmcnt(0)" ::: "memory");
    __builtin_amdgcn_fence(__ATOMIC_RELEASE, "agent");
    asm volatile("s_waitcnt vmcnt(0)" ::: "memory");
    grid.sync();
    __builtin_amdgcn_fence(__ATOMIC_ACQUIRE, "agent");
    asm volatile("s_waitcnt vmcnt(0)" ::: "memory");
    __syncthreads();
}
__global__ void __launch_bounds__(512, 2) fwd_megakernel(Params Pk) {
    extern __shared__ __attribute__((aligned(16))) unsigned char smem[];
    lds_t lds = (lds_t)smem;
    cg::grid_group grid = cg::this_grid();
    volatile LAS unsigned* xst = (volatile LAS unsigned*)(lds + 131072);
    if (threadIdx.x == 0) { xst[0] = 0u; xst[1] = 0u; xst[2] = 0u; xst[3] = 0u; }
    __syncthreads();
    const XcdBarrier xb = xcd_barrier_post((unsigned*)(getP()->ws + WS_BAR), xst);
    phase_mods(*getP(), lds);
    phase_convert(*getP(), lds, 0, 0, (int)gridDim.x);
    xcd_barrier(xb);
    if (getP()->ws == nullptr) gsync(grid);
#pragma unroll 1
    for (int l = 0; l < DEPTH; ++l) {
#pragma unroll 1
        for (int j = 0; j < 3; ++j) {
            phase_modnorm(*getP(), l, j, l == 0 && j == 0);
            xcd_barrier(xb);
            CPR P = *getP();
            bf16_t* H = (bf16_t*)(P.ws + WS_H); bf16_t* PBp = (bf16_t*)(P.ws + WS_PB);
            const float* mods_l = (const float*)(P.ws + WS_MODS) + (size_t)l * 5 * 9216;
            pg8::Gemm g2;
            if (j != 1) {
                const int s = j >> 1;
                pg8::Gemm g; g.A = H; g.Bt = (const bf16_t*)(P.ws + WS_WFI) + (size_t)(l * 2 + s) * 5632 * 1024; g.M = NT; g.N = 5632; g.K = 1024; g.lda = 1024; g.ldb = 1024;
                pg8::StaticOrder S; S.init(g.M, g.N, (int)gridDim.x, (int)blockIdx.x);
                EpiSwiGLU E; E.O = PBp;
                pg8::gemm_phase(lds, g, S, E);
                xcd_barrier(xb);
                g2.A = PBp; g2.Bt = (const bf16_t*)(P.ws + WS_WFO) + (size_t)(l * 2 + s) * 1024 * DFF; g2.M = NLAT; g2.N = 1024; g2.K = DFF; g2.lda = DFF; g2.ldb = DFF;
            } else {
                {
                    pg8::Gemm g; g.A = H; g.Bt = (const bf16_t*)(P.ws + WS_WIN) + (size_t)l * NINP * 1024; g.M = NT; g.N = NINP; g.K = 1024; g.lda = 1024; g.ldb = 1024;
                    pg8::StaticOrder S; S.init(g.M, g.N, (int)gridDim.x, (int)blockIdx.x);
                    EpiInProj E; E.Pb = PBp; E.Pg = (float*)(P.ws + WS_PG);
                    pg8::gemm_phase(lds, g, S, E);
                }
                xcd_barrier(xb);
                phase_mixers(*getP(), l, lds);
                xcd_barrier(xb);
                phase_post(*getP(), l);
                xcd_barrier(xb);
                {
                    pg8::Gemm g; g.A = (const bf16_t*)(P.ws + WS_GB); g.Bt = (const bf16_t*)(P.ws + WS_WGLU) + (size_t)l * 256 * 256; g.M = NT; g.N = 256; g.K = 256; g.lda = 256; g.ldb = 256;
                    pg8::StaticOrder S; S.init(g.M, g.N, (int)gridDim.x, (int)blockIdx.x);
                    EpiGLU E; E.G = (const bf16_t*)(P.ws + WS_GB); E.bglu = P.in[I_S5BGLU] + l * 256; E.O = H;
                    pg8::gemm_phase(lds, g, S, E);
                }
                xcd_barrier(xb);
                g2.A = H; g2.Bt = (const bf16_t*)(P.ws + WS_WOUT) + (size_t)l * 1024 * 1024; g2.M = NLAT; g2.N = 1024; g2.K = 1024; g2.lda = 1024; g2.ldb = 1024;
            }
            {
                pg8::StaticOrder S; S.init(g2.M, g2.N, (int)gridDim.x, (int)blockIdx.x);
                EpiResid E; E.xlat = P.out; E.xctx = (float*)(P.ws + WS_CTXX); E.gate_l = mods_l + (3 * j + 2) * 1024; E.coef = (j == 1) ? 1.0f : 0.5f;
                pg8::gemm_phase(lds, g2, S, E);
                pg8::Gemm g3 = g2; g3.A = g2.A + (size_t)NLAT * g2.lda; g3.M = NCTX; g3.K = 256;
                pg8::SplitKOrder S3; S3.init(g3.M, g3.N, g2.K / 256, (int)gridDim.x, (int)blockIdx.x);
                EpiSlab E3; E3.slab = (float*)(P.ws + WS_SLAB);
                pg8::gemm_phase(lds, g3, S3, E3);
            }
            xcd_barrier(xb);
        }
    }
    phase_final(*getP());
}

extern "C" void kernel_launch(void* const* d_in, const int* in_sizes, int n_in, void* d_out, int out_size, void* d_ws, size_t ws_size, hipStream_t stream) {
    constexpr int LDS_BYTES = 131072 + 64;
    static int grid = 0;
    if (grid == 0) {
        if (n_in != 35 || ws_size < WS_END) { fprintf(stderr, "kernel_launch: expected 35 inputs and >= %zu bytes of workspace; got %d, %zu\n", (size_t)WS_END, n_in, ws_size); grid = -1; return; }
        int dev = 0, cus = 0, per_cu = 0;
        hipGetDevice(&dev);
        hipDeviceGetAttribute(&cus, hipDeviceAttributeMultiprocessorCount, dev);
        if (hipFuncSetAttribute((const void*)fwd_megakernel, hipFuncAttributeMaxDynamicSharedMemorySize, LDS_BYTES) != hipSuccess) { fprintf(stderr, "kernel_launch: hipFuncSetAttribute failed\n"); grid = -1; return; }
        if (hipOccupancyMaxActiveBlocksPerMultiprocessor(&per_cu, (const void*)fwd_megakernel, 512, LDS_BYTES) != hipSuccess || per_cu < 1) { fprintf(stderr, "kernel_launch: occupancy query says %d blocks per CU\n", per_cu); per_cu = 1; }
        (void)hipGetLastError();
        grid = cus;
    }
    if (grid < 0) return;
    Params p{};
    for (int i = 0; i < 35; ++i) p.in[i] = (const float*)d_in[i];
    p.out = (float*)d_out; p.ws = (unsigned char*)d_ws;
    if (hipMemsetAsync((char*)d_ws + WS_BAR, 0, SZ_BAR, stream) != hipSuccess) { fprintf(stderr, "kernel_launch: memset of the barrier words failed\n"); return; }
    void* args[] = {&p};
    hipError_t e = hipLaunchCooperativeKernel((const void*)fwd_megakernel, dim3(grid), dim3(512), args, LDS_BYTES, stream);
    if (e != hipSuccess) fprintf(stderr, "cooperative launch failed: %s (grid %d)\n", hipGetErrorString(e), grid);
}
```

Baseline: 9.587 ms.

## Software-pipeline chunk preprocessing into prior chunk's phases in GLA/SSD/mLSTM scans

Restructures the GLA, SSD and mLSTM chunk scans so that the next chunk's elementwise preprocessing (gate cumsum, conv+SiLU, decay-weighted K/B transposes) runs inside the current chunk's barrier-separated phases. This removes one __syncthreads-separated serial phase per chunk. It needs double-buffered KWT/XT/BWT/DEC buffers, which grows dynamic LDS from 128 KiB to 136 KiB. The larger LDS footprint and more subtle buffer ordering could lower occupancy or create hazards; the mLSTM stabiliser state is now computed early from FV/MV for staging.

```diff
diff --git a/kernel.hip b/kernel.hip
--- a/kernel.hip
+++ b/kernel.hip
@@ -540,43 +540,34 @@
           *(LAS u32x4*)(QRp_ + t_ * LDT + c8_ * 16) = q8; *(LAS u32x4*)(KRp_ + t_ * LDT + c8_ * 16) = k8; \
           _Pragma("unroll") for (int i_ = 0; i_ < 4; ++i_) { *(LAS bf16_t*)(VTp_ + (c8_ * 8 + 2 * i_) * LDT + t_ * 2) = (bf16_t)(v8[i_] & 0xffffu); *(LAS bf16_t*)(VTp_ + (c8_ * 8 + 2 * i_ + 1) * LDT + t_ * 2) = (bf16_t)(v8[i_] >> 16); } \
           if (tid < 256) { const int t2_ = tid >> 2, r4_ = tid & 3; *(LAS f32x4*)(LRp_ + t2_ * 16 + r4_ * 4) = lr4; } } } while (0)
+    constexpr int D_KW = 112128 - 46080, D_DEC = 121344 - 79872;
+    float bl[8];
+#define GLA_B1(pp_) do { LAS float* LRp_ = LR + (pp_) * (D_LR / 4); float run_ = 0.f; \
+        _Pragma("unroll") for (int i_ = 0; i_ < 8; ++i_) { const int t_ = o * 8 + i_; float dot_ = bias; \
+            _Pragma("unroll") for (int r4_ = 0; r4_ < 4; ++r4_) { const f32x4 x_ = *(const LAS f32x4*)(LRp_ + t_ * 16 + r4_ * 4); dot_ += x_[0] * wreg[4 * r4_] + x_[1] * wreg[4 * r4_ + 1] + x_[2] * wreg[4 * r4_ + 2] + x_[3] * wreg[4 * r4_ + 3]; } \
+            run_ += logsigf_(dot_) * (1.0f / 16.0f); bl[i_] = run_; } \
+        TOT[o * 64 + d] = run_; } while (0)
+#define GLA_B2(pp_) do { lds_t QRp_ = QR + (pp_) * D_GA; lds_t KRp_ = KR + (pp_) * D_GA; float pre_ = 0.f, tot_ = 0.f; \
+        _Pragma("unroll") for (int o2_ = 0; o2_ < 8; ++o2_) { const float v_ = TOT[o2_ * 64 + d]; if (o2_ < o) pre_ += v_; tot_ += v_; } \
+        float kw_[8]; const float et_ = __expf(tot_); \
+        _Pragma("unroll") for (int i_ = 0; i_ < 8; ++i_) { const int t_ = o * 8 + i_; const float bb_ = pre_ + bl[i_]; const float enb_ = __expf(-bb_); \
+            const float qv_ = bf2f(*(const LAS bf16_t*)(QRp_ + t_ * LDT + d * 2)), kv_ = bf2f(*(const LAS bf16_t*)(KRp_ + t_ * LDT + d * 2)); \
+            *(LAS bf16_t*)(QT + t_ * LDT + d * 2) = f2bf(qv_ * 0.125f * __expf(bb_)); *(LAS bf16_t*)(KT + t_ * LDT + d * 2) = f2bf(kv_ * enb_); kw_[i_] = kv_ * (et_ * enb_); } \
+        u32x4 w_; w_.x = cvt_pk_bf16(kw_[0], kw_[1]); w_.y = cvt_pk_bf16(kw_[2], kw_[3]); w_.z = cvt_pk_bf16(kw_[4], kw_[5]); w_.w = cvt_pk_bf16(kw_[6], kw_[7]); \
+        *(LAS u32x4*)(KWT + (pp_) * D_KW + d * LDT + o * 16) = w_; if (o == 0) (DEC + (pp_) * (D_DEC / 4))[d] = et_; } while (0)
     GLA_ISSUE(0);
     GLA_STAGE(0);
     GLA_ISSUE(1);
+    __syncthreads();
+    GLA_B1(0);
+    __syncthreads();
+    GLA_B2(0);
     __syncthreads();
 #pragma unroll 1
     for (int cc = 0; cc < 132; ++cc) {
         {
             const int seg = cc >= 4, c = seg ? cc - 4 : cc, L = seg ? SEQ : CTXL; const int pb = cc & 1;
-            lds_t QRc = QR + pb * D_GA; lds_t KRc = KR + pb * D_GA; lds_t VTc = VT + pb * D_GA; LAS float* LRc = LR + pb * (D_LR / 4);
-            float bl[8]; float run = 0.f;
-#pragma unroll
-            for (int i = 0; i < 8; ++i) {
-                const int t = o * 8 + i; float dot = bias;
-#pragma unroll
-                for (int r4 = 0; r4 < 4; ++r4) { const f32x4 x = *(const LAS f32x4*)(LRc + t * 16 + r4 * 4); dot += x[0] * wreg[4 * r4] + x[1] * wreg[4 * r4 + 1] + x[2] * wreg[4 * r4 + 2] + x[3] * wreg[4 * r4 + 3]; }
-                run += logsigf_(dot) * (1.0f / 16.0f); bl[i] = run;
-            }
-            TOT[o * 64 + d] = run;
-            __syncthreads();
-            {
-                float pre = 0.f, tot = 0.f;
-#pragma unroll
-                for (int o2 = 0; o2 < 8; ++o2) { const float v = TOT[o2 * 64 + d]; if (o2 < o) pre += v; tot += v; }
-                float kw[8]; const float et = __expf(tot);
-#pragma unroll
-                for (int i = 0; i < 8; ++i) {
-                    const int t = o * 8 + i; const float bb = pre + bl[i]; const float enb = __expf(-bb);
-                    const float qv = bf2f(*(const LAS bf16_t*)(QRc + t * LDT + d * 2)), kv = bf2f(*(const LAS bf16_t*)(KRc + t * LDT + d * 2));
-                    *(LAS bf16_t*)(QT + t * LDT + d * 2) = f2bf(qv * 0.125f * __expf(bb));
-                    *(LAS bf16_t*)(KT + t * LDT + d * 2) = f2bf(kv * enb);
-                    kw[i] = kv * (et * enb);
-                }
-                u32x4 w; w.x = cvt_pk_bf16(kw[0], kw[1]); w.y = cvt_pk_bf16(kw[2], kw[3]); w.z = cvt_pk_bf16(kw[4], kw[5]); w.w = cvt_pk_bf16(kw[6], kw[7]);
-                *(LAS u32x4*)(KWT + d * LDT + o * 16) = w;
-                if (o == 0) DEC[d] = et;
-            }
-            __syncthreads();
+            lds_t VTc = VT + pb * D_GA; lds_t KWTc = KWT + pb * D_KW; LAS float* DECc = DEC + pb * (D_DEC / 4);
             f32x4 oacc[2];
 #pragma unroll
             for (int i = 0; i < 2; ++i) {
@@ -590,6 +581,7 @@
                 oacc[i] = (f32x4){0.f, 0.f, 0.f, 0.f};
                 mma_tile<true, 2, LDT, LDT>(oacc[i], QT, tm * 16, ST, tn * 16, fr, fq);
             }
+            if (cc + 1 < 132) { GLA_STAGE(pb ^ 1); if (cc + 2 < 132) GLA_ISSUE(cc + 2); }
             __syncthreads();
             {
                 const int t = tm * 16 + fr; const int lp = c * 64 + t, p = dir ? (L - 1 - lp) : lp;
@@ -601,17 +593,21 @@
                     u32x2 w; w.x = cvt_pk_bf16(oacc[i][0], oacc[i][1]); w.y = cvt_pk_bf16(oacc[i][2], oacc[i][3]);
                     *(u32x2*)(orow + tn * 16 + fq * 4) = w;
                 }
-                const f32x4 dv = *(const LAS f32x4*)(DEC + tm * 16 + fq * 4);
+            }
+            GLA_B1(pb ^ 1);
+            __syncthreads();
+            {
+                const f32x4 dv = *(const LAS f32x4*)(DECc + tm * 16 + fq * 4);
 #pragma unroll
                 for (int i = 0; i < 2; ++i) {
                     const int tn = tn0 + i;
                     sacc[i] *= dv;
-                    mma_tile<false, 2, LDT, LDT>(sacc[i], KWT, tm * 16, VTc, tn * 16, fr, fq);
+                    mma_tile<false, 2, LDT, LDT>(sacc[i], KWTc, tm * 16, VTc, tn * 16, fr, fq);
                     u32x2 w; w.x = cvt_pk_bf16(sacc[i][0], sacc[i][1]); w.y = cvt_pk_bf16(sacc[i][2], sacc[i][3]);
                     *(LAS u32x2*)(ST + (tn * 16 + fr) * LDT + (tm * 16 + fq * 4) * 2) = w;
                 }
             }
-            if (cc + 1 < 132) { GLA_STAGE(pb ^ 1); if (cc + 2 < 132) GLA_ISSUE(cc + 2); }
+            GLA_B2(pb ^ 1);
             __syncthreads();
         }
     }
@@ -651,35 +647,33 @@
             *(LAS u32x4*)(RAWp_ + (rr_ ? 65 : 0) * RS + cgp_ * 128 + c8_ * 16) = (lph_ >= 0 && lph_ < LS_) ? rw[3] : (u32x4){0u, 0u, 0u, 0u}; } \
         if (wid == 0) { const float dt_ = softplusf_(dtraw + dtb); const float cum_ = wave_scan_add(dt_ * nega, lane); DTVp_[lane] = dt_; CUMp_[lane] = cum_; \
             const float clv_ = __int_as_float(__builtin_amdgcn_readlane(__float_as_int(cum_), 63)); EWVp_[lane] = __expf(clv_ - cum_); } } while (0)
+    constexpr int D_XB = 119072 - 18432;
+#define SSD_BCB(pp_) do { lds_t RAWp_ = RAW + (pp_) * D_SB; LAS float* EWVp_ = EWV + (pp_) * (D_SB / 4); float bw_[8]; \
+        _Pragma("unroll") for (int g_ = 1; g_ < 3; ++g_) { \
+            float prev_ = bf2f(*(const LAS bf16_t*)(RAWp_ + (o * 8 + 0) * RS + g_ * 128 + d * 2)), cur_ = bf2f(*(const LAS bf16_t*)(RAWp_ + (o * 8 + 1) * RS + g_ * 128 + d * 2)); \
+            _Pragma("unroll") for (int i_ = 0; i_ < 8; ++i_) { const int t_ = o * 8 + i_; const float nxt_ = bf2f(*(const LAS bf16_t*)(RAWp_ + (t_ + 2) * RS + g_ * 128 + d * 2)); \
+                const float v_ = siluf_(w0[g_] * prev_ + w1[g_] * cur_ + w2[g_] * nxt_ + wb[g_]); prev_ = cur_; cur_ = nxt_; \
+                if (g_ == 1) { *(LAS bf16_t*)(BM + t_ * LDT + d * 2) = f2bf(v_); bw_[i_] = v_ * EWVp_[t_]; } else { *(LAS bf16_t*)(CM + t_ * LDT + d * 2) = f2bf(v_); } } } \
+        u32x4 w_; w_.x = cvt_pk_bf16(bw_[0], bw_[1]); w_.y = cvt_pk_bf16(bw_[2], bw_[3]); w_.z = cvt_pk_bf16(bw_[4], bw_[5]); w_.w = cvt_pk_bf16(bw_[6], bw_[7]); \
+        *(LAS u32x4*)(BWT + (pp_) * D_XB + d * LDT + o * 16) = w_; } while (0)
+#define SSD_BX(pp_) do { lds_t RAWp_ = RAW + (pp_) * D_SB; LAS float* DTVp_ = DTV + (pp_) * (D_SB / 4); float xt_[8]; \
+        float prev_ = bf2f(*(const LAS bf16_t*)(RAWp_ + (o * 8 + 0) * RS + d * 2)), cur_ = bf2f(*(const LAS bf16_t*)(RAWp_ + (o * 8 + 1) * RS + d * 2)); \
+        _Pragma("unroll") for (int i_ = 0; i_ < 8; ++i_) { const int t_ = o * 8 + i_; const float nxt_ = bf2f(*(const LAS bf16_t*)(RAWp_ + (t_ + 2) * RS + d * 2)); \
+            const float v_ = siluf_(w0[0] * prev_ + w1[0] * cur_ + w2[0] * nxt_ + wb[0]); prev_ = cur_; cur_ = nxt_; \
+            *(LAS bf16_t*)(XS + t_ * LDT + d * 2) = f2bf(v_); xt_[i_] = v_ * DTVp_[t_]; } \
+        u32x4 w_; w_.x = cvt_pk_bf16(xt_[0], xt_[1]); w_.y = cvt_pk_bf16(xt_[2], xt_[3]); w_.z = cvt_pk_bf16(xt_[4], xt_[5]); w_.w = cvt_pk_bf16(xt_[6], xt_[7]); \
+        *(LAS u32x4*)(XT + (pp_) * D_XB + d * LDT + o * 16) = w_; } while (0)
     SSD_ISSUE(0);
     SSD_STAGE(0, 0);
     SSD_ISSUE(1);
+    __syncthreads();
+    SSD_BCB(0); SSD_BX(0);
     __syncthreads();
 #pragma unroll 1
     for (int cc = 0; cc < 132; ++cc) {
         {
             const int seg = cc >= 4, c = seg ? cc - 4 : cc, L = seg ? SEQ : CTXL; const int pb = cc & 1;
-            lds_t RAWc = RAW + pb * D_SB; LAS float* CUMc = CUM + pb * (D_SB / 4); LAS float* DTVc = DTV + pb * (D_SB / 4); LAS float* EWVc = EWV + pb * (D_SB / 4);
-            {
-                float xt[8], bw[8];
-#pragma unroll
-                for (int g = 0; g < 3; ++g) {
-                    float prev = bf2f(*(const LAS bf16_t*)(RAWc + (o * 8 + 0) * RS + g * 128 + d * 2)), cur = bf2f(*(const LAS bf16_t*)(RAWc + (o * 8 + 1) * RS + g * 128 + d * 2));
-#pragma unroll
-                    for (int i = 0; i < 8; ++i) {
-                        const int t = o * 8 + i; const float nxt = bf2f(*(const LAS bf16_t*)(RAWc + (t + 2) * RS + g * 128 + d * 2)); const float dtv_ = DTVc[t], ewv_ = EWVc[t];
-                        const float v = siluf_(w0[g] * prev + w1[g] * cur + w2[g] * nxt + wb[g]); prev = cur; cur = nxt;
-                        if (g == 0) { *(LAS bf16_t*)(XS + t * LDT + d * 2) = f2bf(v); xt[i] = v * dtv_; }
-                        else if (g == 1) { *(LAS bf16_t*)(BM + t * LDT + d * 2) = f2bf(v); bw[i] = v * ewv_; }
-                        else { *(LAS bf16_t*)(CM + t * LDT + d * 2) = f2bf(v); }
-                    }
-                }
-                u32x4 w; w.x = cvt_pk_bf16(xt[0], xt[1]); w.y = cvt_pk_bf16(xt[2], xt[3]); w.z = cvt_pk_bf16(xt[4], xt[5]); w.w = cvt_pk_bf16(xt[6], xt[7]);
-                *(LAS u32x4*)(XT + d * LDT + o * 16) = w;
-                w.x = cvt_pk_bf16(bw[0], bw[1]); w.y = cvt_pk_bf16(bw[2], bw[3]); w.z = cvt_pk_bf16(bw[4], bw[5]); w.w = cvt_pk_bf16(bw[6], bw[7]);
-                *(LAS u32x4*)(BWT + d * LDT + o * 16) = w;
-            }
-            __syncthreads();
+            LAS float* CUMc = CUM + pb * (D_SB / 4); lds_t XTc = XT + pb * D_XB; lds_t BWTc = BWT + pb * D_XB;
             f32x4 yacc[2];
             {
                 const int t = tm * 16 + fr; const float ct = CUMc[t]; const float ect = __expf(ct);
@@ -697,6 +691,7 @@
                     yacc[i] *= ect;
                 }
             }
+            if (cc + 1 < 132) { SSD_STAGE(cc + 1, pb ^ 1); if (cc + 2 < 132) SSD_ISSUE(cc + 2); }
             __syncthreads();
             {
                 const int t = tm * 16 + fr; const int lp = c * 64 + t, p = dir ? (L - 1 - lp) : lp;
@@ -704,24 +699,28 @@
 #pragma unroll
                 for (int i = 0; i < 2; ++i) {
                     const int tn = tn0 + i, p0 = tn * 16 + fq * 4;
-                    mma_tile<true, 2, LDT, LDT>(yacc[i], SC, tm * 16, XT, tn * 16, fr, fq);
+                    mma_tile<true, 2, LDT, LDT>(yacc[i], SC, tm * 16, XTc, tn * 16, fr, fq);
                     {
                         const u32x2 xs = *(const LAS u32x2*)(XS + t * LDT + p0 * 2);
                         yacc[i][0] += dskv * bflo(xs.x); yacc[i][1] += dskv * bfhi(xs.x); yacc[i][2] += dskv * bflo(xs.y); yacc[i][3] += dskv * bfhi(xs.y); }
                     u32x2 w; w.x = cvt_pk_bf16(yacc[i][0], yacc[i][1]); w.y = cvt_pk_bf16(yacc[i][2], yacc[i][3]);
                     *(u32x2*)(orow + p0) = w;
                 }
+            }
+            SSD_BCB(pb ^ 1);
+            __syncthreads();
+            {
                 const float ecl_in = CUMc[63]; const float ecl = __expf(ecl_in);
 #pragma unroll
                 for (int i = 0; i < 2; ++i) {
                     const int tn = tn0 + i;
                     sacc[i] *= ecl;
-                    mma_tile<false, 2, LDT, LDT>(sacc[i], BWT, tm * 16, XT, tn * 16, fr, fq);
+                    mma_tile<false, 2, LDT, LDT>(sacc[i], BWTc, tm * 16, XTc, tn * 16, fr, fq);
                     u32x2 w; w.x = cvt_pk_bf16(sacc[i][0], sacc[i][1]); w.y = cvt_pk_bf16(sacc[i][2], sacc[i][3]);
                     *(LAS u32x2*)(ST + (tn * 16 + fr) * LDT + (tm * 16 + fq * 4) * 2) = w;
                 }
             }
-            if (cc + 1 < 132) { SSD_STAGE(cc + 1, pb ^ 1); if (cc + 2 < 132) SSD_ISSUE(cc + 2); }
+            SSD_BX(pb ^ 1);
             __syncthreads();
         }
     }
@@ -756,7 +755,7 @@
         { const int th_ = tid & 31; const int rr_ = th_ >> 4, rem_ = th_ & 15, cgp_ = rem_ >> 3, c8_ = rem_ & 7; ML_LD(rw[2], c_ * 64 + (rr_ ? 64 : -1)); } \
         { const int t_ = tid >> 3, c8_ = tid & 7; const int lp_ = c_ * 64 + t_, p_ = dir ? (L_ - 1 - lp_) : lp_; v8 = *(const u32x4*)(PB + (size_t)tok_row(sg_, b, p_, false) * NINP + ML_V + h * 64 + c8_ * 8); } \
         { const int lp_ = c_ * 64 + lane, p_ = dir ? (L_ - 1 - lp_) : lp_; const float* pg_ = PG + (size_t)tok_row(sg_, b, p_, false) * PGW + 64 + dir * 8 + h; graw_i = pg_[0]; graw_f = pg_[4]; } } while (0)
-#define ML_STAGE(cn_, pp_) do { const int sgS_ = (cn_) >= 4, cS_ = sgS_ ? (cn_) - 4 : (cn_), LS_ = sgS_ ? SEQ : CTXL; \
+#define ML_STAGE(cn_, pp_, ms_) do { const int sgS_ = (cn_) >= 4, cS_ = sgS_ ? (cn_) - 4 : (cn_), LS_ = sgS_ ? SEQ : CTXL; \
         lds_t RAWp_ = RAW + (pp_) * D_RAW; lds_t VTp_ = VT + (pp_) * D_VT; LAS float* FVp_ = FV + (pp_) * (D_G / 4); LAS float* AVp_ = AV + (pp_) * (D_G / 4); LAS float* MVp_ = MV + (pp_) * (D_G / 4); LAS float* KWEp_ = KWE + (pp_) * (D_G / 4); \
         asm volatile("s_waitcnt vmcnt(0)" ::: "memory"); \
         _Pragma("unroll") for (int k_ = 0; k_ < 2; ++k_) { const int idx_ = tid + 512 * k_; const int rr_ = idx_ >> 4, rem_ = idx_ & 15, cgp_ = rem_ >> 3, c8_ = rem_ & 7; *(LAS u32x4*)(RAWp_ + (rr_ + 1) * RS + cgp_ * 128 + c8_ * 16) = rw[k_]; } \
@@ -765,35 +764,32 @@
         { const int t_ = tid >> 3, c8_ = tid & 7; \
           _Pragma("unroll") for (int i_ = 0; i_ < 4; ++i_) { *(LAS bf16_t*)(VTp_ + (c8_ * 8 + 2 * i_) * LDT + t_ * 2) = (bf16_t)(v8[i_] & 0xffffu); *(LAS bf16_t*)(VTp_ + (c8_ * 8 + 2 * i_ + 1) * LDT + t_ * 2) = (bf16_t)(v8[i_] >> 16); } } \
         if (wid == 0) { const float ig_ = graw_i + gbi, lf_ = logsigf_(graw_f + gbf); \
-            const float F_ = wave_scan_add(lf_, lane); const float a_ = ig_ - F_; const float M_ = fmaxf(wave_scan_max(a_, lane), m_s); \
+            const float F_ = wave_scan_add(lf_, lane); const float a_ = ig_ - F_; const float M_ = fmaxf(wave_scan_max(a_, lane), (ms_)); \
             FVp_[lane] = F_; AVp_[lane] = a_; MVp_[lane] = M_; \
             const float m63_ = __int_as_float(__builtin_amdgcn_readlane(__float_as_int(M_), 63)); KWEp_[lane] = __expf(a_ - m63_); } } while (0)
+    constexpr int D_KW = 111648 - 18432;
+#define ML_BQ(pp_) do { lds_t RAWp_ = RAW + (pp_) * D_RAW; \
+        float prev_ = bf2f(*(const LAS bf16_t*)(RAWp_ + (o * 8 + 0) * RS + d * 2)), cur_ = bf2f(*(const LAS bf16_t*)(RAWp_ + (o * 8 + 1) * RS + d * 2)); \
+        _Pragma("unroll") for (int i_ = 0; i_ < 8; ++i_) { const int t_ = o * 8 + i_; const float nxt_ = bf2f(*(const LAS bf16_t*)(RAWp_ + (t_ + 2) * RS + d * 2)); \
+            const float v_ = siluf_(w0[0] * prev_ + w1[0] * cur_ + w2[0] * nxt_ + wb[0]); prev_ = cur_; cur_ = nxt_; *(LAS bf16_t*)(QM + t_ * LDT + d * 2) = f2bf(v_); } } while (0)
+#define ML_BK(pp_) do { lds_t RAWp_ = RAW + (pp_) * D_RAW; LAS float* KWEp_ = KWE + (pp_) * (D_G / 4); float kw_[8]; \
+        float prev_ = bf2f(*(const LAS bf16_t*)(RAWp_ + (o * 8 + 0) * RS + 128 + d * 2)), cur_ = bf2f(*(const LAS bf16_t*)(RAWp_ + (o * 8 + 1) * RS + 128 + d * 2)); \
+        _Pragma("unroll") for (int i_ = 0; i_ < 8; ++i_) { const int t_ = o * 8 + i_; const float nxt_ = bf2f(*(const LAS bf16_t*)(RAWp_ + (t_ + 2) * RS + 128 + d * 2)); \
+            const float v_ = siluf_(w0[1] * prev_ + w1[1] * cur_ + w2[1] * nxt_ + wb[1]); prev_ = cur_; cur_ = nxt_; \
+            const float kk_ = v_ * 0.125f; *(LAS bf16_t*)(KM + t_ * LDT + d * 2) = f2bf(kk_); kw_[i_] = kk_ * KWEp_[t_]; } \
+        u32x4 w_; w_.x = cvt_pk_bf16(kw_[0], kw_[1]); w_.y = cvt_pk_bf16(kw_[2], kw_[3]); w_.z = cvt_pk_bf16(kw_[4], kw_[5]); w_.w = cvt_pk_bf16(kw_[6], kw_[7]); \
+        *(LAS u32x4*)(KWT + (pp_) * D_KW + d * LDT + o * 16) = w_; } while (0)
     ML_ISSUE(0);
-    ML_STAGE(0, 0);
+    ML_STAGE(0, 0, 0.f);
     ML_ISSUE(1);
+    __syncthreads();
+    ML_BQ(0); ML_BK(0);
     __syncthreads();
 #pragma unroll 1
     for (int cc = 0; cc < 132; ++cc) {
         {
             const int seg = cc >= 4, c = seg ? cc - 4 : cc, L = seg ? SEQ : CTXL; const int pb = cc & 1;
-            lds_t RAWc = RAW + pb * D_RAW; lds_t VTc = VT + pb * D_VT; LAS float* FVc = FV + pb * (D_G / 4); LAS float* AVc = AV + pb * (D_G / 4); LAS float* MVc = MV + pb * (D_G / 4); LAS float* KWEc = KWE + pb * (D_G / 4);
-            {
-                float kw[8];
-#pragma unroll
-                for (int g = 0; g < 2; ++g) {
-                    float prev = bf2f(*(const LAS bf16_t*)(RAWc + (o * 8 + 0) * RS + g * 128 + d * 2)), cur = bf2f(*(const LAS bf16_t*)(RAWc + (o * 8 + 1) * RS + g * 128 + d * 2));
-#pragma unroll
-                    for (int i = 0; i < 8; ++i) {
-                        const int t = o * 8 + i; const float nxt = bf2f(*(const LAS bf16_t*)(RAWc + (t + 2) * RS + g * 128 + d * 2));
-                        const float v = siluf_(w0[g] * prev + w1[g] * cur + w2[g] * nxt + wb[g]); prev = cur; cur = nxt;
-                        if (g == 0) { *(LAS bf16_t*)(QM + t * LDT + d * 2) = f2bf(v); }
-                        else { const float kk = v * 0.125f; *(LAS bf16_t*)(KM + t * LDT + d * 2) = f2bf(kk); kw[i] = kk * KWEc[t]; }
-                    }
-                }
-                u32x4 w; w.x = cvt_pk_bf16(kw[0], kw[1]); w.y = cvt_pk_bf16(kw[2], kw[3]); w.z = cvt_pk_bf16(kw[4], kw[5]); w.w = cvt_pk_bf16(kw[6], kw[7]);
-                *(LAS u32x4*)(KWT + d * LDT + o * 16) = w;
-            }
-            __syncthreads();
+            lds_t VTc = VT + pb * D_VT; LAS float* FVc = FV + pb * (D_G / 4); LAS float* AVc = AV + pb * (D_G / 4); LAS float* MVc = MV + pb * (D_G / 4); lds_t KWTc = KWT + pb * D_KW;
             f32x4 hacc[3];
             const int trow = tm * 16 + fr; const float Mt = MVc[trow];
             {
@@ -814,10 +810,12 @@
                 hacc[2] = (f32x4){0.f, 0.f, 0.f, 0.f};
                 if (extra) { mma_tile<true, 2, LDT, LDT>(hacc[2], QM, tm * 16, CT, 64, fr, fq); hacc[2] *= winter; }
             }
+            if (cc + 1 < 132) { const float msn = FVc[63] + MVc[63]; ML_STAGE(cc + 1, pb ^ 1, msn); if (cc + 2 < 132) ML_ISSUE(cc + 2); }
             __syncthreads();
 #pragma unroll
             for (int i = 0; i < 2; ++i) mma_tile<true, 2, LDT, LDT>(hacc[i], WM, tm * 16, VTc, (tn0 + i) * 16, fr, fq);
             if (extra) { mma_tile<true, 2, LDT, LDT>(hacc[2], WM, tm * 16, VTc, 64, fr, fq); DEN[fq * 64 + trow] = hacc[2][0]; }
+            ML_BQ(pb ^ 1);
             __syncthreads();
             {
                 const int lp = c * 64 + trow, p = dir ? (L - 1 - lp) : lp;
@@ -833,19 +831,19 @@
                 for (int i = 0; i < 2; ++i) {
                     const int tn = tn0 + i;
                     cacc[i] *= decay;
-                    mma_tile<false, 2, LDT, LDT>(cacc[i], KWT, tm * 16, VTc, tn * 16, fr, fq);
+                    mma_tile<false, 2, LDT, LDT>(cacc[i], KWTc, tm * 16, VTc, tn * 16, fr, fq);
                     u32x2 w; w.x = cvt_pk_bf16(cacc[i][0], cacc[i][1]); w.y = cvt_pk_bf16(cacc[i][2], cacc[i][3]);
                     *(LAS u32x2*)(CT + (tn * 16 + fr) * LDT + (tm * 16 + fq * 4) * 2) = w;
                 }
                 if (extra) {
                     cacc[2] *= decay;
-                    mma_tile<false, 2, LDT, LDT>(cacc[2], KWT, tm * 16, VTc, 64, fr, fq);
+                    mma_tile<false, 2, LDT, LDT>(cacc[2], KWTc, tm * 16, VTc, 64, fr, fq);
                     u32x2 w; w.x = cvt_pk_bf16(cacc[2][0], cacc[2][1]); w.y = cvt_pk_bf16(cacc[2][2], cacc[2][3]);
                     *(LAS u32x2*)(CT + (64 + fr) * LDT + (tm * 16 + fq * 4) * 2) = w;
                 }
                 m_s = FVc[63] + M63;
             }
-            if (cc + 1 < 132) { ML_STAGE(cc + 1, pb ^ 1); if (cc + 2 < 132) ML_ISSUE(cc + 2); }
+            ML_BK(pb ^ 1);
             __syncthreads();
         }
     }
@@ -1057,7 +1055,7 @@
     extern __shared__ __attribute__((aligned(16))) unsigned char smem[];
     lds_t lds = (lds_t)smem;
     cg::grid_group grid = cg::this_grid();
-    volatile LAS unsigned* xst = (volatile LAS unsigned*)(lds + 131072);
+    volatile LAS unsigned* xst = (volatile LAS unsigned*)(lds + 139264);
     if (threadIdx.x == 0) { xst[0] = 0u; xst[1] = 0u; xst[2] = 0u; xst[3] = 0u; }
     __syncthreads();
     const XcdBarrier xb = xcd_barrier_post((unsigned*)(getP()->ws + WS_BAR), xst);
@@ -1120,7 +1118,7 @@
 }
 
 extern "C" void kernel_launch(void* const* d_in, const int* in_sizes, int n_in, void* d_out, int out_size, void* d_ws, size_t ws_size, hipStream_t stream) {
-    constexpr int LDS_BYTES = 131072 + 64;
+    constexpr int LDS_BYTES = 139264 + 64;
     static int grid = 0;
     if (grid == 0) {
         if (n_in != 35 || ws_size < WS_END) { fprintf(stderr, "kernel_launch: expected 35 inputs and >= %zu bytes of workspace; got %d, %zu\n", (size_t)WS_END, n_in, ws_size); grid = -1; return; }
```

Result: no change. 9.501 ms (-0.9%).
